# Kernel optimization log

Hardware: AMD Instinct MI355X
Metric: run time of the kernel (lower is better)

## Reference

```python
"""Hybrid chunk-causal streaming encoder trunk: DEPTH interleaved residual layers.

Layer i uses token mixer (i mod 2): 0 = Mamba-2 SSD mixer, 1 = differential attention.
Every layer is followed by a gated ConvFFN channel mixer. All sub-layers are pre-RMSNorm residual.

Inputs:
  x         (BATCH, SEQ, D_MODEL) float32  residual stream
  positions (BATCH, SEQ) int32             absolute frame positions (stream offset + index)
  plus per-layer parameters (see setup_inputs)
Output:
  (BATCH, SEQ, D_MODEL) float32
"""
import math
import jax, jax.numpy as jnp
from jax import lax

D_MODEL = 1024
BATCH = 8
SEQ = 2048
DEPTH = 4

CHUNK = 64
N_MIXERS = 2
N_SSD_LAYERS = (DEPTH + 1) // 2
N_ATTN_LAYERS = DEPTH // 2
EPS = 1e-6

SSD_EXPAND = 2
SSD_D_INNER = SSD_EXPAND * D_MODEL
SSD_HEAD_DIM = 64
SSD_HEADS = SSD_D_INNER // SSD_HEAD_DIM
SSD_GROUPS = 4
SSD_HEADS_PER_GROUP = SSD_HEADS // SSD_GROUPS
SSD_STATE = 128
SSD_CONV = 4
SSD_CONV_CH = SSD_D_INNER + 2 * SSD_GROUPS * SSD_STATE
SSD_IN = SSD_D_INNER + SSD_CONV_CH + SSD_HEADS

ATTN_HEADS = 8
ATTN_HEAD_DIM = D_MODEL // ATTN_HEADS // 2
ATTN_V_DIM = 2 * ATTN_HEAD_DIM
ATTN_IN = 3 * D_MODEL
ROPE_THETA = 500000.0
ROPE_DIM = ATTN_HEAD_DIM // 4
Q_BLOCK = 128

D_FF = 2816
FFN_CONV = 3


def rmsnorm(x, g):
    xf = x.astype(jnp.float32)
    y = xf * lax.rsqrt(jnp.mean(xf * xf, axis=-1, keepdims=True) + EPS)
    return (y * g).astype(x.dtype)


def causal_dwconv(x, w, b):
    k_width = w.shape[0]
    s = x.shape[1]
    xp = jnp.pad(x, ((0, 0), (k_width - 1, 0), (0, 0)))
    y = b
    for k in range(k_width):
        y = y + w[k] * xp[:, k:k + s]
    return y


def rope_tables(positions):
    inv_freq = ROPE_THETA ** (-jnp.arange(0, ROPE_DIM, 2, dtype=jnp.float32) / ROPE_DIM)
    ang = positions.astype(jnp.float32)[..., None] * inv_freq
    return jnp.cos(ang), jnp.sin(ang)


def apply_partial_rope(t, cos, sin):
    half = ROPE_DIM // 2
    c = cos[:, :, None, None, :]
    s = sin[:, :, None, None, :]
    tf = t.astype(jnp.float32)
    x1, x2, rest = tf[..., :half], tf[..., half:ROPE_DIM], tf[..., ROPE_DIM:]
    out = jnp.concatenate([x1 * c - x2 * s, x2 * c + x1 * s, rest], axis=-1)
    return out.astype(t.dtype)


def ssd_mixer(xn, in_w, conv_w, conv_b, dt_bias, a_log, d_skip, norm_g, out_w):
    b, s, _ = xn.shape
    nc = s // CHUNK
    G, R, P, N = SSD_GROUPS, SSD_HEADS_PER_GROUP, SSD_HEAD_DIM, SSD_STATE
    proj = xn @ in_w
    z = proj[..., :SSD_D_INNER]
    xbc = proj[..., SSD_D_INNER:SSD_D_INNER + SSD_CONV_CH]
    dt = proj[..., SSD_D_INNER + SSD_CONV_CH:]
    xbc = jax.nn.silu(causal_dwconv(xbc, conv_w, conv_b))
    xs = xbc[..., :SSD_D_INNER].reshape(b, nc, CHUNK, G, R, P)
    Bm = xbc[..., SSD_D_INNER:SSD_D_INNER + G * N].reshape(b, nc, CHUNK, G, N)
    Cm = xbc[..., SSD_D_INNER + G * N:].reshape(b, nc, CHUNK, G, N)
    dt = jax.nn.softplus(dt + dt_bias).reshape(b, nc, CHUNK, G, R)
    a = -jnp.exp(a_log).reshape(G, R)
    dA = (dt * a).transpose(0, 3, 4, 1, 2)
    x_dt = xs * dt[..., None]
    a_cs = jnp.cumsum(dA, axis=-1)
    seg = a_cs[..., :, None] - a_cs[..., None, :]
    tril = jnp.tril(jnp.ones((CHUNK, CHUNK), dtype=bool))
    lmat = jnp.where(tril, jnp.exp(jnp.where(tril, seg, -jnp.inf)), 0.0)
    cb = jnp.einsum("bclgn,bcsgn->bgcls", Cm, Bm)
    y_diag = jnp.einsum("bgrcls,bcsgrp->bclgrp", cb[:, :, None] * lmat, x_dt)
    decay = jnp.exp(a_cs[..., -1:] - a_cs)
    states = jnp.einsum("bclgn,bgrcl,bclgrp->cbgrpn", Bm, decay, x_dt)
    chunk_decay = jnp.exp(a_cs[..., -1]).transpose(3, 0, 1, 2)

    def step(h, inp):
        st, dec = inp
        return dec[..., None, None] * h + st, h

    _, h_in = lax.scan(step, jnp.zeros_like(states[0]), (states, chunk_decay))
    y_off = jnp.einsum("bclgn,cbgrpn,bgrcl->bclgrp", Cm, h_in, jnp.exp(a_cs))
    y = y_diag + y_off + xs * d_skip.reshape(G, R)[:, :, None]
    y = y.reshape(b, s, SSD_D_INNER)
    yg = (y * jax.nn.silu(z)).reshape(b, s, G, SSD_D_INNER // G)
    yg = rmsnorm(yg, 1.0).reshape(b, s, SSD_D_INNER) * norm_g
    return yg.astype(xn.dtype) @ out_w


def diff_attention(xn, cos, sin, in_w, q_norm_g, k_norm_g, lq1, lk1, lq2, lk2,
                   subln_g, out_w, lambda_init):
    b, s, _ = xn.shape
    H, HD = ATTN_HEADS, ATTN_HEAD_DIM
    proj = xn @ in_w
    q = proj[..., :D_MODEL].reshape(b, s, H, 2, HD)
    k = proj[..., D_MODEL:2 * D_MODEL].reshape(b, s, H, 2, HD)
    v = proj[..., 2 * D_MODEL:].reshape(b, s, H, ATTN_V_DIM)
    q = apply_partial_rope(rmsnorm(q, q_norm_g), cos, sin)
    k = apply_partial_rope(rmsnorm(k, k_norm_g), cos, sin)
    lam = (jnp.exp(jnp.sum(lq1.astype(jnp.float32) * lk1.astype(jnp.float32)))
           - jnp.exp(jnp.sum(lq2.astype(jnp.float32) * lk2.astype(jnp.float32)))
           + lambda_init)
    scale = 1.0 / math.sqrt(HD)
    outs = []
    for blk in range(s // Q_BLOCK):
        q0, q1 = blk * Q_BLOCK, (blk + 1) * Q_BLOCK
        qb = q[:, q0:q1]
        kc = k[:, :q1]
        vc = v[:, :q1]
        sc = jnp.einsum("bqhcd,bkhcd->bhcqk", qb, kc).astype(jnp.float32) * scale
        q_chunk = (q0 + jnp.arange(Q_BLOCK)) // CHUNK
        k_chunk = jnp.arange(q1) // CHUNK
        allowed = k_chunk[None, :] <= q_chunk[:, None]
        sc = jnp.where(allowed, sc, -jnp.inf)
        p = jax.nn.softmax(sc, axis=-1)
        attn = p[:, :, 0] - lam * p[:, :, 1]
        outs.append(jnp.einsum("bhqk,bkhe->bqhe", attn.astype(v.dtype), vc))
    o = jnp.concatenate(outs, axis=1)
    o = rmsnorm(o, subln_g) * (1.0 - lambda_init)
    return o.reshape(b, s, H * ATTN_V_DIM).astype(xn.dtype) @ out_w


def conv_ffn(xn, up_w, conv_w, conv_b, down_w):
    h = causal_dwconv(xn @ up_w, conv_w, conv_b)
    g, u = h[..., :D_FF], h[..., D_FF:]
    return (jax.nn.silu(g) * u) @ down_w


def setup_inputs(seed: int = 0) -> dict:
    key = jax.random.key(seed)
    ks = jax.random.split(key, 32)
    f32 = jnp.float32

    def nrm(k, shape, std):
        return jax.random.normal(k, shape, f32) * std

    def gain(k, shape):
        return 1.0 + 0.05 * jax.random.normal(k, shape, f32)

    out_scale = 1.0 / math.sqrt(2 * DEPTH)
    x = jax.random.normal(ks[0], (BATCH, SEQ, D_MODEL), f32)
    start = jax.random.randint(ks[1], (BATCH,), 0, 64) * CHUNK
    positions = (start[:, None] + jnp.arange(SEQ)[None, :]).astype(jnp.int32)
    dt0 = jnp.exp(jax.random.uniform(ks[6], (N_SSD_LAYERS, SSD_HEADS), f32,
                                     math.log(0.001), math.log(0.1)))
    return {
        "x": x,
        "positions": positions,
        "norm_mix_g": gain(ks[2], (DEPTH, D_MODEL)),
        "norm_ffn_g": gain(ks[3], (DEPTH, D_MODEL)),
        "ssd_in_w": nrm(ks[4], (N_SSD_LAYERS, D_MODEL, SSD_IN), D_MODEL ** -0.5),
        "ssd_conv_w": nrm(ks[5], (N_SSD_LAYERS, SSD_CONV, SSD_CONV_CH), SSD_CONV ** -0.5),
        "ssd_conv_b": nrm(ks[7], (N_SSD_LAYERS, SSD_CONV_CH), 0.02),
        "ssd_dt_bias": dt0 + jnp.log(-jnp.expm1(-dt0)),
        "ssd_a_log": jnp.log(jax.random.uniform(ks[8], (N_SSD_LAYERS, SSD_HEADS), f32, 1.0, 16.0)),
        "ssd_d": gain(ks[9], (N_SSD_LAYERS, SSD_HEADS)),
        "ssd_norm_g": gain(ks[10], (N_SSD_LAYERS, SSD_D_INNER)),
        "ssd_out_w": nrm(ks[11], (N_SSD_LAYERS, SSD_D_INNER, D_MODEL), SSD_D_INNER ** -0.5 * out_scale),
        "attn_in_w": nrm(ks[12], (N_ATTN_LAYERS, D_MODEL, ATTN_IN), D_MODEL ** -0.5),
        "attn_q_norm_g": gain(ks[13], (N_ATTN_LAYERS, ATTN_HEAD_DIM)),
        "attn_k_norm_g": gain(ks[14], (N_ATTN_LAYERS, ATTN_HEAD_DIM)),
        "attn_lq1": nrm(ks[15], (N_ATTN_LAYERS, ATTN_HEAD_DIM), 0.1),
        "attn_lk1": nrm(ks[16], (N_ATTN_LAYERS, ATTN_HEAD_DIM), 0.1),
        "attn_lq2": nrm(ks[17], (N_ATTN_LAYERS, ATTN_HEAD_DIM), 0.1),
        "attn_lk2": nrm(ks[18], (N_ATTN_LAYERS, ATTN_HEAD_DIM), 0.1),
        "attn_subln_g": gain(ks[19], (N_ATTN_LAYERS, ATTN_V_DIM)),
        "attn_out_w": nrm(ks[20], (N_ATTN_LAYERS, D_MODEL, D_MODEL), D_MODEL ** -0.5 * out_scale),
        "ffn_up_w": nrm(ks[21], (DEPTH, D_MODEL, 2 * D_FF), D_MODEL ** -0.5),
        "ffn_conv_w": nrm(ks[22], (DEPTH, FFN_CONV, 2 * D_FF), FFN_CONV ** -0.5),
        "ffn_conv_b": nrm(ks[23], (DEPTH, 2 * D_FF), 0.02),
        "ffn_down_w": nrm(ks[24], (DEPTH, D_FF, D_MODEL), D_FF ** -0.5 * out_scale),
    }


def reference(x, positions, norm_mix_g, norm_ffn_g,
              ssd_in_w, ssd_conv_w, ssd_conv_b, ssd_dt_bias, ssd_a_log, ssd_d,
              ssd_norm_g, ssd_out_w,
              attn_in_w, attn_q_norm_g, attn_k_norm_g, attn_lq1, attn_lk1,
              attn_lq2, attn_lk2, attn_subln_g, attn_out_w,
              ffn_up_w, ffn_conv_w, ffn_conv_b, ffn_down_w):
    cos, sin = rope_tables(positions)
    for i in range(DEPTH):
        j = i // N_MIXERS
        h = rmsnorm(x, norm_mix_g[i])
        if i % N_MIXERS == 0:
            x = x + ssd_mixer(h, ssd_in_w[j], ssd_conv_w[j], ssd_conv_b[j],
                              ssd_dt_bias[j], ssd_a_log[j], ssd_d[j],
                              ssd_norm_g[j], ssd_out_w[j])
        else:
            lambda_init = 0.8 - 0.6 * math.exp(-0.3 * i)
            x = x + diff_attention(h, cos, sin, attn_in_w[j], attn_q_norm_g[j],
                                   attn_k_norm_g[j], attn_lq1[j], attn_lk1[j],
                                   attn_lq2[j], attn_lk2[j], attn_subln_g[j],
                                   attn_out_w[j], lambda_init)
        h = rmsnorm(x, norm_ffn_g[i])
        x = x + conv_ffn(h, ffn_up_w[i], ffn_conv_w[i], ffn_conv_b[i], ffn_down_w[i])
    return x
```

## Files before the change

kernel.hip:

```cpp
#include <hip/hip_runtime.h>
#include <stdint.h>
#include <math.h>
#include <cstdio>
__device__ __forceinline__ int hw_lane_() { unsigned m = ~0u; asm volatile("" : "+s"(m)); return (int)__builtin_amdgcn_mbcnt_hi(m, __builtin_amdgcn_mbcnt_lo(m, 0u)); }
#define HW_LANE() hw_lane_()
template <int CTRL> __device__ __forceinline__ float xl_dpp(float v) { return __builtin_bit_cast(float, __builtin_amdgcn_mov_dpp(__builtin_bit_cast(int, v), CTRL, 0xF, 0xF, true)); }
__device__ __forceinline__ float xl_swap16_sum(float v) { const auto r = __builtin_amdgcn_permlane16_swap(__builtin_bit_cast(unsigned, v), __builtin_bit_cast(unsigned, v), false, false); const unsigned r0 = r[0], r1 = r[1]; return __builtin_bit_cast(float, r0) + __builtin_bit_cast(float, r1); }
__device__ __forceinline__ float xl_swap32_sum(float v) { const auto r = __builtin_amdgcn_permlane32_swap(__builtin_bit_cast(unsigned, v), __builtin_bit_cast(unsigned, v), false, false); const unsigned r0 = r[0], r1 = r[1]; return __builtin_bit_cast(float, r0) + __builtin_bit_cast(float, r1); }
__device__ __forceinline__ float xl_swap16_max(float v) { const auto r = __builtin_amdgcn_permlane16_swap(__builtin_bit_cast(unsigned, v), __builtin_bit_cast(unsigned, v), false, false); const unsigned r0 = r[0], r1 = r[1]; return fmaxf(__builtin_bit_cast(float, r0), __builtin_bit_cast(float, r1)); }
__device__ __forceinline__ float xl_swap32_max(float v) { const auto r = __builtin_amdgcn_permlane32_swap(__builtin_bit_cast(unsigned, v), __builtin_bit_cast(unsigned, v), false, false); const unsigned r0 = r[0], r1 = r[1]; return fmaxf(__builtin_bit_cast(float, r0), __builtin_bit_cast(float, r1)); }
__device__ __forceinline__ float xl_xor16(float v, bool odd16) { const auto r = __builtin_amdgcn_permlane16_swap(__builtin_bit_cast(unsigned, v), __builtin_bit_cast(unsigned, v), false, false); const unsigned r0 = r[0], r1 = r[1]; return __builtin_bit_cast(float, odd16 ? r0 : r1); }
__device__ __forceinline__ float xl_sum4(float v) { v += xl_dpp<0xB1>(v); v += xl_dpp<0x4E>(v); return v; }
__device__ __forceinline__ float xl_sum8(float v) { v = xl_sum4(v); v += xl_dpp<0x141>(v); return v; }
__device__ __forceinline__ float xl_sum16(float v) { v = xl_sum8(v); v += xl_dpp<0x140>(v); return v; }
__device__ __forceinline__ float xl_sum64(float v) { v = xl_sum16(v); v = xl_swap16_sum(v); return xl_swap32_sum(v); }
__device__ __forceinline__ float xl_max64(float v) { v = fmaxf(v, xl_dpp<0xB1>(v)); v = fmaxf(v, xl_dpp<0x4E>(v)); v = fmaxf(v, xl_dpp<0x141>(v)); v = fmaxf(v, xl_dpp<0x140>(v)); v = xl_swap16_max(v); return xl_swap32_max(v); }
__device__ __forceinline__ float xl_scan64(float v) {
    v += xl_dpp<0x111>(v); v += xl_dpp<0x112>(v); v += xl_dpp<0x114>(v); v += xl_dpp<0x118>(v);
    v += __builtin_bit_cast(float, __builtin_amdgcn_update_dpp(0, __builtin_bit_cast(int, v), 0x142, 0xA, 0xF, false));
    v += __builtin_bit_cast(float, __builtin_amdgcn_update_dpp(0, __builtin_bit_cast(int, v), 0x143, 0xC, 0xF, false));
    return v;
}
#ifndef PG8_SP2
#define PG8_SP2 1
#endif
namespace pg8 {
#define PG8_LAS __attribute__((address_space(3)))
typedef unsigned short bf16_t;
typedef short bf16x8 __attribute__((ext_vector_type(8)));
typedef float f32x4 __attribute__((ext_vector_type(4)));
typedef unsigned u32x4 __attribute__((ext_vector_type(4)));
typedef unsigned u32x2 __attribute__((ext_vector_type(2)));
constexpr int BM = 256, BK = 64, HALF = 128, HTB = HALF * BK * 2  , STAGE_BYTES = 8 * HTB, NXCD = 8, WGM = 8;

__host__ __device__ __forceinline__ int lds_byte(int r, int c) { const int st = (r >> 4) * 2 + (c >> 5), rr = r & 15, cc = c & 31, ob = rr * 64 + cc * 2; return st * 1024 + (ob ^ (((ob >> 9) & 1) << 5)); }
__host__ __device__ __forceinline__ void stage_rc(int b, int& R, int& C) { const int st = b / 1024, sb = b % 1024, swz = sb ^ (((sb >> 9) & 1) << 5); R = (st >> 1) * 16 + swz / 64; C = (st & 1) * 32 + (swz % 64) / 2; }
__host__ __device__ __forceinline__ int perm32(int rho) { const int n = rho >> 4, i = rho & 15; return 8 * (i >> 2) + 4 * n + (i & 3); }

struct Unit { int pm, pn; };
struct Gemm { const bf16_t* A; const bf16_t* Bt; int lda, K, a_stride, a_off; };

struct StaticOrder {
    int nM, nN, nwg, G, c;
    __host__ __device__ void init(int nM_, int nN_, int G_, int c_) { nM = nM_; nN = nN_; nwg = nM * nN; G = G_; c = c_; }
    __host__ __device__ bool next(int i, Unit& u) const {
        const long L = (long)i * G + c; if (L >= nwg) return false;
        int wgid = (int)L; { const int q = nwg / NXCD, r = nwg % NXCD, xcd = wgid % NXCD, off = wgid / NXCD; wgid = (xcd < r ? xcd * (q + 1) : r * (q + 1) + (xcd - r) * q) + off; }
        const int nig = WGM * nN, gid = wgid / nig, fm = gid * WGM, gsz = (nM - fm) < WGM ? (nM - fm) : WGM;
        u.pm = fm + ((wgid % nig) % gsz); u.pn = (wgid % nig) / gsz; return true;
    }
};

__device__ __forceinline__ unsigned cvt_pk_bf16(float lo, float hi) { unsigned r; asm volatile("v_cvt_pk_bf16_f32 %0, %1, %2" : "=v"(r) : "v"(lo), "v"(hi)); return r; }

template <class Epi, class Sched>
__device__ __forceinline__ void gemm_phase(PG8_LAS unsigned char* lds, PG8_LAS unsigned char* elds, const Gemm g, const Sched& S, const Epi& E, const int wave_s) {
    int tid = wave_s * 64 + HW_LANE(); asm volatile("" : "+v"(tid));
    const int wid = __builtin_amdgcn_readfirstlane(tid >> 6), lane = tid & 63, wr = wid >> 2, wc = wid & 3, fr = lane & 15, fq = lane >> 4;
    const int K = g.K, nt = K / BK, lda = g.lda;
    unsigned voffA[2], voffB[2]; int aoff, boff;
#define PG8_LANECONST() do { int t_ = wave_s * 64 + HW_LANE(); asm volatile("" : "+v"(t_)); const int fr_ = t_ & 15, fq_ = (t_ >> 4) & 3; \
        _Pragma("unroll") for (int i = 0; i < 2; ++i) { int R, C; stage_rc(t_ * 16 + i * 8192, R, C); const int Rb = Epi::PERM ? ((R & ~31) + perm32(R & 31)) : R; \
            const int Ra = Epi::ROWIL ? ((R & ~63) | ((R & 15) << 2) | ((R >> 4) & 3)) : R;     \
            voffA[i] = (unsigned)(Ra * lda + C) * 2u; voffB[i] = (unsigned)(Rb * K + C) * 2u; } \
        aoff = lds_byte(wr * 64 + fr_, fq_ * 8); boff = lds_byte(wc * 32 + fr_, fq_ * 8); } while (0)
    PG8_LANECONST();
    const size_t kstep = (size_t)(BK * 2);
    const size_t hstepA = (size_t)HALF * lda * 2, hstepB = (size_t)HALF * K * 2;
    const size_t tstepB = 2 * hstepB;
    const unsigned ldsw = (unsigned)wid * 1024u;
#define PG8_SA(b, h) (((b) * 2 + (h)) * HTB)
#define PG8_SB(b, h) ((4 + (b) * 2 + (h)) * HTB)
#define PG8_STAGE(bufoff, gbase, voff) do { _Pragma("unroll") for (int _i = 0; _i < 2; ++_i) \
        __builtin_amdgcn_global_load_lds((const unsigned*)((const char*)(gbase) + (voff)[_i]), (PG8_LAS unsigned*)(lds + (bufoff) + ldsw + _i * 8192), 16, 0, 0); } while (0)
#define PG8_LDA(dst, b, h) do { _Pragma("unroll") for (int m = 0; m < 4; ++m) _Pragma("unroll") for (int k = 0; k < 2; ++k) dst[m][k] = *(const PG8_LAS bf16x8*)(lds + PG8_SA(b, h) + aoff + m * 2048 + k * 1024); } while (0)
#define PG8_LDB(dst, b, h) do { _Pragma("unroll") for (int n = 0; n < 2; ++n) _Pragma("unroll") for (int k = 0; k < 2; ++k) dst[n][k] = *(const PG8_LAS bf16x8*)(lds + PG8_SB(b, h) + boff + n * 2048 + k * 1024); } while (0)
#define PG8_MMA(ai, bj, At, Bt) do { __builtin_amdgcn_s_setprio(1); _Pragma("unroll") for (int m = 0; m < 4; ++m) _Pragma("unroll") for (int n = 0; n < 2; ++n) _Pragma("unroll") for (int k = 0; k < 2; ++k) \
        acc[ai][bj][m][n] = __builtin_amdgcn_mfma_f32_16x16x32_bf16(Bt[n][k], At[m][k], acc[ai][bj][m][n], 0, 0, 0); __builtin_amdgcn_s_setprio(0); } while (0)
#define PG8_WAIT_V(n) asm volatile("s_waitcnt vmcnt(" #n ")" ::: "memory")
#define PG8_WAIT_L(n) asm volatile("s_waitcnt lgkmcnt(" #n ")" ::: "memory")
#define PG8_BAR __builtin_amdgcn_s_barrier()
#define PG8_SCHED __builtin_amdgcn_sched_barrier(0)
    Unit cur, nxt; int ui = 0;
    if (!S.next(0, cur)) return;
    if constexpr (Epi::KGROUP) E.unit_begin(cur, elds, wave_s);
    float zf = 0.f; if constexpr (!Epi::KGROUP) asm volatile("" : "+v"(zf));
    f32x4 acc[2][2][4][2];
#pragma unroll
    for (int a = 0; a < 2; ++a)
#pragma unroll
        for (int b = 0; b < 2; ++b)
#pragma unroll
            for (int m = 0; m < 4; ++m)
#pragma unroll
                for (int n = 0; n < 2; ++n) acc[a][b][m][n] = (f32x4){zf, zf, zf, zf};
    bf16x8 At[4][2], B0[2][2], B1[2][2];
    const char* cA = (const char*)g.A + ((long)cur.pm * g.a_stride + g.a_off) * (long)lda * 2; const char* cB = (const char*)g.Bt + (size_t)cur.pn * tstepB;
#if PG8_SP2
    PG8_STAGE(PG8_SB(0, 0), cB, voffB); PG8_STAGE(PG8_SB(0, 1), cB + hstepB, voffB); PG8_STAGE(PG8_SA(0, 0), cA, voffA); PG8_STAGE(PG8_SA(0, 1), cA + hstepA, voffA);
    if (wr == 1) PG8_BAR;
    PG8_WAIT_V(2); PG8_BAR;
    PG8_STAGE(PG8_SB(1, 0), cB + kstep, voffB); PG8_STAGE(PG8_SA(1, 0), cA + kstep, voffA); PG8_STAGE(PG8_SB(1, 1), cB + hstepB + kstep, voffB);
    PG8_WAIT_V(6); PG8_BAR;
#else
    PG8_STAGE(PG8_SB(0, 0), cB, voffB); PG8_STAGE(PG8_SA(0, 0), cA, voffA); PG8_STAGE(PG8_SB(0, 1), cB + hstepB, voffB); PG8_STAGE(PG8_SA(0, 1), cA + hstepA, voffA);
    if (wr == 1) PG8_BAR;
    PG8_WAIT_V(4); PG8_BAR;
    PG8_STAGE(PG8_SB(1, 0), cB + kstep, voffB); PG8_STAGE(PG8_SA(1, 0), cA + kstep, voffA); PG8_STAGE(PG8_SB(1, 1), cB + hstepB + kstep, voffB);
    PG8_WAIT_V(6); PG8_BAR;
#endif
    for (;;) {
        const bool has_next = S.next(ui + 1, nxt);
        const char* nA = has_next ? (const char*)g.A + ((long)nxt.pm * g.a_stride + g.a_off) * (long)lda * 2 : cA; const char* nB = has_next ? (const char*)g.Bt + (size_t)nxt.pn * tstepB : cB;
        for (int t = 0; t < nt; t += 2) {
            const bool last = (t == nt - 2);
            const char* a1 = cA + (size_t)(t + 1) * kstep;
            const char* a2 = last ? nA : cA + (size_t)(t + 2) * kstep; const char* b2 = last ? nB : cB + (size_t)(t + 2) * kstep;
            const char* a3 = a2 + kstep; const char* b3 = b2 + kstep;
            if constexpr (Epi::KGROUP) { if (t > 0 && (t & 7) == 0) E.kgroup(acc, t >> 3, wr, elds); }
#if PG8_SP2
            PG8_LDB(B0, 0, 0); PG8_LDB(B1, 0, 1); PG8_SCHED; PG8_LDA(At, 0, 0); PG8_STAGE(PG8_SA(1, 1), a1 + hstepA, voffA);
            PG8_WAIT_V(8); PG8_WAIT_L(0); PG8_BAR; PG8_MMA(0, 0, At, B0); PG8_MMA(0, 1, At, B1); PG8_BAR; PG8_SCHED;
            PG8_LDA(At, 0, 1); PG8_STAGE(PG8_SB(0, 0), b2, voffB); PG8_STAGE(PG8_SB(0, 1), b2 + hstepB, voffB); PG8_STAGE(PG8_SA(0, 0), a2, voffA);
            PG8_WAIT_V(8); PG8_WAIT_L(0); PG8_BAR; PG8_MMA(1, 0, At, B0); PG8_MMA(1, 1, At, B1); PG8_BAR; PG8_SCHED;
            PG8_LDB(B0, 1, 0); PG8_LDB(B1, 1, 1); PG8_SCHED; PG8_LDA(At, 1, 0); PG8_STAGE(PG8_SA(0, 1), a2 + hstepA, voffA);
            PG8_WAIT_V(8); PG8_WAIT_L(0); PG8_BAR; PG8_MMA(0, 0, At, B0); PG8_MMA(0, 1, At, B1); PG8_BAR; PG8_SCHED;
            PG8_LDA(At, 1, 1); PG8_STAGE(PG8_SB(1, 0), b3, voffB); PG8_STAGE(PG8_SB(1, 1), b3 + hstepB, voffB); PG8_STAGE(PG8_SA(1, 0), a3, voffA);
            PG8_WAIT_V(8); PG8_WAIT_L(0); PG8_BAR; PG8_MMA(1, 0, At, B0); PG8_MMA(1, 1, At, B1); PG8_BAR; PG8_SCHED;
#else
            PG8_LDB(B0, 0, 0); PG8_SCHED; PG8_LDA(At, 0, 0); PG8_STAGE(PG8_SA(1, 1), a1 + hstepA, voffA);
            PG8_WAIT_L(8); PG8_BAR; PG8_WAIT_L(0); PG8_MMA(0, 0, At, B0); PG8_BAR; PG8_SCHED;
            PG8_LDB(B1, 0, 1); PG8_STAGE(PG8_SB(0, 0), b2, voffB);
            PG8_BAR; PG8_WAIT_L(0); PG8_MMA(0, 1, At, B1); PG8_BAR;
            PG8_LDA(At, 0, 1); PG8_STAGE(PG8_SA(0, 0), a2, voffA);
            PG8_BAR; PG8_WAIT_L(0); PG8_MMA(1, 0, At, B0); PG8_BAR; PG8_SCHED;
            PG8_STAGE(PG8_SB(0, 1), b2 + hstepB, voffB);
            PG8_WAIT_V(6); PG8_BAR; PG8_MMA(1, 1, At, B1); PG8_BAR;
            PG8_LDB(B0, 1, 0); PG8_SCHED; PG8_LDA(At, 1, 0); PG8_STAGE(PG8_SA(0, 1), a2 + hstepA, voffA);
            PG8_WAIT_L(8); PG8_BAR; PG8_WAIT_L(0); PG8_MMA(0, 0, At, B0); PG8_BAR; PG8_SCHED;
            PG8_LDB(B1, 1, 1); PG8_STAGE(PG8_SB(1, 0), b3, voffB);
            PG8_BAR; PG8_WAIT_L(0); PG8_MMA(0, 1, At, B1); PG8_BAR;
            PG8_LDA(At, 1, 1); PG8_STAGE(PG8_SA(1, 0), a3, voffA);
            PG8_BAR; PG8_WAIT_L(0); PG8_MMA(1, 0, At, B0); PG8_BAR; PG8_SCHED;
            PG8_STAGE(PG8_SB(1, 1), b3 + hstepB, voffB);
            PG8_WAIT_V(6); PG8_BAR; PG8_MMA(1, 1, At, B1); PG8_BAR;
#endif
        }
        if (wr == 0) PG8_BAR;
        E(acc, cur, wr, wc, elds);
        if (!has_next) break;
#pragma unroll
        for (int a = 0; a < 2; ++a)
#pragma unroll
            for (int b = 0; b < 2; ++b)
#pragma unroll
                for (int m = 0; m < 4; ++m)
#pragma unroll
                    for (int n = 0; n < 2; ++n) acc[a][b][m][n] = (f32x4){zf, zf, zf, zf};
        cur = nxt; cA = nA; cB = nB; ++ui;
        if constexpr (Epi::KGROUP) E.unit_begin(cur, elds, wave_s);
        PG8_LANECONST();
        if (wr == 1) PG8_BAR;
    }
    PG8_WAIT_V(0);
    PG8_BAR;
#undef PG8_LANECONST
#undef PG8_SA
#undef PG8_SB
#undef PG8_STAGE
#undef PG8_LDA
#undef PG8_LDB
#undef PG8_MMA
}
}
namespace epi {
using pg8::f32x4; using pg8::u32x4; using pg8::u32x2; using pg8::bf16_t; using pg8::Unit; using pg8::cvt_pk_bf16;
constexpr int MROWS = 16384, DMODEL = 1024;
constexpr float EPS = 1e-6f;
#define EPI_LAS __attribute__((address_space(3)))

__device__ __forceinline__ float row_rstd(const float* ssq, int row) {
    const f32x4 a = *(const f32x4*)(ssq + (size_t)row * 4);
    const float s = (a[0] + a[1]) + (a[2] + a[3]);
    return 1.0f / sqrtf(s * (1.0f / DMODEL) + EPS);
}
template <int MSTEP> __device__ __forceinline__ void rstd8(const float* ssq, int row0, bool clamp, float (&rs)[2][4]) {
    f32x4 p[2][4];
#pragma unroll
    for (int ai = 0; ai < 2; ++ai)
#pragma unroll
        for (int m = 0; m < 4; ++m) { int row = row0 + ai * 128 + m * MSTEP; if (clamp) row = row < 0 ? 0 : (row >= MROWS ? MROWS - 1 : row); p[ai][m] = *(const f32x4*)(ssq + (size_t)row * 4); }
#pragma unroll
    for (int ai = 0; ai < 2; ++ai)
#pragma unroll
        for (int m = 0; m < 4; ++m) { const f32x4 a = p[ai][m]; rs[ai][m] = 1.0f / sqrtf(((a[0] + a[1]) + (a[2] + a[3])) * (1.0f / DMODEL) + EPS); }
}
template <int CTRL> __device__ __forceinline__ float dppf(float old, float src) {
    return __builtin_bit_cast(float, __builtin_amdgcn_update_dpp(__builtin_bit_cast(int, old), __builtin_bit_cast(int, src), CTRL, 0xF, 0xF, false));
}
template <int CTRL> __device__ __forceinline__ float dppa(float src) {
    return __builtin_bit_cast(float, __builtin_amdgcn_mov_dpp(__builtin_bit_cast(int, src), CTRL, 0xF, 0xF, true));
}
__device__ __forceinline__ f32x4 silu4(f32x4 v) {
    const f32x4 t = v * (-1.4426950408889634f); f32x4 e;
#pragma unroll
    for (int i = 0; i < 4; ++i) e[i] = __builtin_amdgcn_exp2f(t[i]);
    e = e + 1.0f;
#pragma unroll
    for (int i = 0; i < 4; ++i) e[i] = __builtin_amdgcn_rcpf(e[i]);
    return v * e;
}
template <int CTRL> __device__ __forceinline__ float dppz(float src) {
    return __builtin_bit_cast(float, __builtin_amdgcn_update_dpp(0, __builtin_bit_cast(int, src), CTRL, 0xF, 0xF, true));
}
__device__ __forceinline__ float silu_fast(float v) { return v * __builtin_amdgcn_rcpf(1.0f + __builtin_amdgcn_exp2f(-1.4426950408889634f * v)); }

#ifndef RES_LO
#define RES_LO 1
#endif
template <int MODE  > struct EpiResidual {
    static constexpr bool PERM = true, ROWIL = false, KGROUP = false;
    const float* xin_f32; float* xout_f32; bf16_t* xh; bf16_t* xl; float* ssq; int dry;
    __device__ __forceinline__ void operator()(f32x4 (&acc)[2][2][4][2], const Unit& u, int wr, int wc, EPI_LAS unsigned char* elds) const {
        int fr, fq; { int t_ = HW_LANE(); asm volatile("" : "+v"(t_)); fr = t_ & 15; fq = (t_ >> 4) & 3; }
        EPI_LAS float* P = (EPI_LAS float*)elds;
        const int col0 = u.pn * 256 + wc * 32 + 8 * fq;
#pragma unroll
        for (int ai = 0; ai < 2; ++ai) {
            u32x4 xa[4][2], xb_[4][2];
#pragma unroll
            for (int m = 0; m < 4; ++m)
#pragma unroll
                for (int bj = 0; bj < 2; ++bj) {
                    const size_t o = (size_t)(u.pm * 256 + ai * 128 + wr * 64 + m * 16 + fr) * DMODEL + col0 + bj * 128;
                    if (MODE == 1) { xa[m][bj] = *(const u32x4*)(xin_f32 + o); xb_[m][bj] = *(const u32x4*)(xin_f32 + o + 4); }
                    else { xa[m][bj] = *(const u32x4*)(xh + o); xb_[m][bj] = RES_LO ? *(const u32x4*)(xl + o) : (u32x4){0u, 0u, 0u, 0u}; }
                }
#pragma unroll
            for (int m = 0; m < 4; ++m) {
                const int row = u.pm * 256 + ai * 128 + wr * 64 + m * 16 + fr;
                float s = 0.f;
#pragma unroll
                for (int bj = 0; bj < 2; ++bj) {
                    const size_t o = (size_t)row * DMODEL + col0 + bj * 128;
                    f32x4 v0, v1;
                    if (MODE == 1) { v0 = __builtin_bit_cast(f32x4, xa[m][bj]); v1 = __builtin_bit_cast(f32x4, xb_[m][bj]); }
                    else {
#pragma unroll
                        for (int i = 0; i < 2; ++i) {
                            v0[2 * i] = __builtin_bit_cast(float, xa[m][bj][i] << 16) + __builtin_bit_cast(float, xb_[m][bj][i] << 16);
                            v0[2 * i + 1] = __builtin_bit_cast(float, xa[m][bj][i] & 0xffff0000u) + __builtin_bit_cast(float, xb_[m][bj][i] & 0xffff0000u);
                            v1[2 * i] = __builtin_bit_cast(float, xa[m][bj][2 + i] << 16) + __builtin_bit_cast(float, xb_[m][bj][2 + i] << 16);
                            v1[2 * i + 1] = __builtin_bit_cast(float, xa[m][bj][2 + i] & 0xffff0000u) + __builtin_bit_cast(float, xb_[m][bj][2 + i] & 0xffff0000u);
                        }
                    }
                    v0 = v0 + acc[ai][bj][m][0]; v1 = v1 + acc[ai][bj][m][1];
                    s += ((v0[0] * v0[0] + v0[1] * v0[1]) + (v0[2] * v0[2] + v0[3] * v0[3])) + ((v1[0] * v1[0] + v1[1] * v1[1]) + (v1[2] * v1[2] + v1[3] * v1[3]));
                    if (MODE == 2) { if (!dry) { *(f32x4*)(xout_f32 + o) = v0; *(f32x4*)(xout_f32 + o + 4) = v1; } }
                    else {
                        u32x4 h; h.x = cvt_pk_bf16(v0[0], v0[1]); h.y = cvt_pk_bf16(v0[2], v0[3]); h.z = cvt_pk_bf16(v1[0], v1[1]); h.w = cvt_pk_bf16(v1[2], v1[3]);
                        u32x4 l;
                        l.x = cvt_pk_bf16(v0[0] - __builtin_bit_cast(float, h.x << 16), v0[1] - __builtin_bit_cast(float, h.x & 0xffff0000u));
                        l.y = cvt_pk_bf16(v0[2] - __builtin_bit_cast(float, h.y << 16), v0[3] - __builtin_bit_cast(float, h.y & 0xffff0000u));
                        l.z = cvt_pk_bf16(v1[0] - __builtin_bit_cast(float, h.z << 16), v1[1] - __builtin_bit_cast(float, h.z & 0xffff0000u));
                        l.w = cvt_pk_bf16(v1[2] - __builtin_bit_cast(float, h.w << 16), v1[3] - __builtin_bit_cast(float, h.w & 0xffff0000u));
                        if (!dry) { *(u32x4*)(xh + o) = h; if (RES_LO) *(u32x4*)(xl + o) = l; }
                    }
                }
                s = xl_swap32_sum(xl_swap16_sum(s));
                if (fq == 0) P[(ai * 128 + wr * 64 + m * 16 + fr) * 4 + wc] = s;
            }
            asm volatile("" ::: "memory");
        }
        asm volatile("s_waitcnt lgkmcnt(0)" ::: "memory"); __builtin_amdgcn_s_barrier(); asm volatile("" ::: "memory");
        { const int t = (wr * 4 + wc) * 64 + fq * 16 + fr; if (t < 256) { const f32x4 p = *(const EPI_LAS f32x4*)(P + t * 4); ssq[(size_t)(u.pm * 256 + t) * 4 + u.pn] = (p[0] + p[1]) + (p[2] + p[3]); } }
        asm volatile("s_waitcnt lgkmcnt(0)" ::: "memory"); __builtin_amdgcn_s_barrier(); asm volatile("" ::: "memory");
    }
};

template <int MODE> struct EpiResidualG {
    static constexpr bool PERM = true, ROWIL = false, KGROUP = true;
    const float* xin_f32; bf16_t* xh; bf16_t* xl; float* ssq; const float* ssqp; int dry;
    __device__ __forceinline__ void unit_begin(const Unit& u, EPI_LAS unsigned char* elds, int wave_s) const {
        int t = wave_s * 64 + HW_LANE(); asm volatile("" : "+v"(t));
        if (t < 256) {
            const f32x4* p = (const f32x4*)(ssqp + (size_t)(u.pm * 256 + t) * 32);
            float r[4];
#pragma unroll
            for (int g = 0; g < 4; ++g) { const f32x4 a = p[2 * g], b = p[2 * g + 1]; r[g] = 1.0f / sqrtf((((a[0] + a[1]) + (a[2] + a[3])) + ((b[0] + b[1]) + (b[2] + b[3]))) * (1.0f / 512.0f) + EPS); }
            *(EPI_LAS f32x4*)(elds + 4096 + t * 16) = (f32x4){r[0] / r[1], r[1] / r[2], r[2] / r[3], r[3]};
        }
    }
    __device__ __forceinline__ void kgroup(f32x4 (&acc)[2][2][4][2], int g, int wr, EPI_LAS unsigned char* elds) const {
        int fr; { int t_ = HW_LANE(); asm volatile("" : "+v"(t_)); fr = t_ & 15; }
        const EPI_LAS float* RG = (const EPI_LAS float*)(elds + 4096) + (g - 1);
#pragma unroll
        for (int ai = 0; ai < 2; ++ai)
#pragma unroll
            for (int m = 0; m < 4; ++m) {
                const float f = RG[(ai * 128 + wr * 64 + m * 16 + fr) * 4];
#pragma unroll
                for (int bj = 0; bj < 2; ++bj) { acc[ai][bj][m][0] *= f; acc[ai][bj][m][1] *= f; }
            }
    }
    __device__ __forceinline__ void operator()(f32x4 (&acc)[2][2][4][2], const Unit& u, int wr, int wc, EPI_LAS unsigned char* elds) const {
        kgroup(acc, 4, wr, elds);
        const EpiResidual<MODE> R{xin_f32, nullptr, xh, xl, ssq, dry};
        R(acc, u, wr, wc, elds);
    }
};

struct EpiSsdIn {
    static constexpr bool PERM = true, ROWIL = false, KGROUP = false;
    bf16_t* proj; float* dt; const float* dtbias; const float* ssq;
    __device__ __forceinline__ void operator()(f32x4 (&acc)[2][2][4][2], const Unit& u, int wr, int wc, EPI_LAS unsigned char*) const {
        int fr, fq; { int t_ = HW_LANE(); asm volatile("" : "+v"(t_)); fr = t_ & 15; fq = (t_ >> 4) & 3; }
        float rsv[2][4]; rstd8<16>(ssq, u.pm * 256 + wr * 64 + fr, false, rsv);
#pragma unroll
        for (int ai = 0; ai < 2; ++ai)
#pragma unroll
            for (int m = 0; m < 4; ++m) {
                const int row = u.pm * 256 + ai * 128 + wr * 64 + m * 16 + fr;
                const float rs = rsv[ai][m];
                if (u.pn < 20) {
#pragma unroll
                    for (int bj = 0; bj < 2; ++bj) {
                        const f32x4 v0 = acc[ai][bj][m][0] * rs, v1 = acc[ai][bj][m][1] * rs;
                        u32x4 w; w.x = cvt_pk_bf16(v0[0], v0[1]); w.y = cvt_pk_bf16(v0[2], v0[3]); w.z = cvt_pk_bf16(v1[0], v1[1]); w.w = cvt_pk_bf16(v1[2], v1[3]);
                        *(u32x4*)(proj + (size_t)row * 5120 + u.pn * 256 + bj * 128 + wc * 32 + 8 * fq) = w;
                    }
                } else if (wc == 0) {
#pragma unroll
                    for (int n = 0; n < 2; ++n) {
                        const int c = 8 * fq + 4 * n;
                        const f32x4 b = *(const f32x4*)(dtbias + c);
                        f32x4 v = acc[ai][0][m][n] * rs + b, o;
#pragma unroll
                        for (int e = 0; e < 4; ++e) o[e] = fmaxf(v[e], 0.f) + log1pf(expf(-fabsf(v[e])));
                        *(f32x4*)(dt + (size_t)row * 32 + c) = o;
                    }
                }
            }
    }
};

struct EpiQKV {
    static constexpr bool PERM = true, ROWIL = false, KGROUP = false;
    bf16_t* proj; const float* ssq; const float* qg; const float* kg; const float* rope;
    __device__ __forceinline__ void operator()(f32x4 (&acc)[2][2][4][2], const Unit& u, int wr, int wc, EPI_LAS unsigned char* elds) const {
        int fr, fq; { int t_ = HW_LANE(); asm volatile("" : "+v"(t_)); fr = t_ & 15; fq = (t_ >> 4) & 3; }
        EPI_LAS float* P = (EPI_LAS float*)elds;
        EPI_LAS f32x4* RT = (EPI_LAS f32x4*)(elds + 8192);
        const bool isqk = u.pn < 8;
        f32x4 rp_[2];
        const int t_id = (wr * 4 + wc) * 64 + fq * 16 + fr;
        if (isqk) {
#pragma unroll
            for (int i = 0; i < 2; ++i) rp_[i] = *(const f32x4*)(rope + (size_t)u.pm * 256 * 16 + (size_t)(t_id * 2 + i) * 4);
        }
        float rsv[2][4]; rstd8<16>(ssq, u.pm * 256 + wr * 64 + fr, false, rsv);
#pragma unroll
        for (int ai = 0; ai < 2; ++ai)
#pragma unroll
            for (int m = 0; m < 4; ++m) {
                const int trow = ai * 128 + wr * 64 + m * 16 + fr;
                const float rs = rsv[ai][m];
#pragma unroll
                for (int bj = 0; bj < 2; ++bj) {
                    acc[ai][bj][m][0] *= rs; acc[ai][bj][m][1] *= rs;
                    if (isqk) {
                        const f32x4 a = acc[ai][bj][m][0], b = acc[ai][bj][m][1];
                        float s = ((a[0] * a[0] + a[1] * a[1]) + (a[2] * a[2] + a[3] * a[3])) + ((b[0] * b[0] + b[1] * b[1]) + (b[2] * b[2] + b[3] * b[3]));
                        s = xl_swap32_sum(xl_swap16_sum(s));
                        if (fq == 0) P[trow * 8 + bj * 4 + wc] = s;
                    }
                }
            }
        if (isqk) { RT[t_id * 2] = rp_[0]; RT[t_id * 2 + 1] = rp_[1]; }
        if (isqk) {
            asm volatile("s_waitcnt lgkmcnt(0)" ::: "memory"); __builtin_amdgcn_s_barrier(); asm volatile("" ::: "memory");
            const float* g = (u.pn < 4) ? qg : kg;
            const int d0 = 32 * (wc & 1) + 8 * fq;
            const f32x4 g0 = *(const f32x4*)(g + d0), g1 = *(const f32x4*)(g + d0 + 4);
            const float qs = (u.pn < 4) ? (1.4426950408889634f * 0.125f) : 1.0f;
            const bool dorope = (wc & 1) == 0;
#pragma unroll
            for (int ai = 0; ai < 2; ++ai)
#pragma unroll
                for (int m = 0; m < 4; ++m) {
                    const int trow = ai * 128 + wr * 64 + m * 16 + fr;
                    const int row = u.pm * 256 + trow;
                    f32x4 c0 = {1.f, 1.f, 1.f, 1.f}, c1 = c0, s0 = {0.f, 0.f, 0.f, 0.f}, s1 = s0;
                    if (dorope && fq < 2) {
                        c0 = RT[trow * 4 + 0]; c1 = RT[trow * 4 + 1]; s0 = RT[trow * 4 + 2]; s1 = RT[trow * 4 + 3];
                        if (fq == 0) { s0 = -s0; s1 = -s1; }
                    }
#pragma unroll
                    for (int bj = 0; bj < 2; ++bj) {
                        const float tot = P[trow * 8 + bj * 4 + wc] + P[trow * 8 + bj * 4 + (wc ^ 1)];
                        const float nr = qs / sqrtf(tot * (1.0f / 64.0f) + EPS);
                        f32x4 v0 = acc[ai][bj][m][0] * g0 * nr, v1 = acc[ai][bj][m][1] * g1 * nr;
                        if (dorope) {
                            f32x4 o0, o1;
#pragma unroll
                            for (int e = 0; e < 4; ++e) { o0[e] = xl_xor16(v0[e], (fq & 1) != 0); o1[e] = xl_xor16(v1[e], (fq & 1) != 0); }
                            v0 = v0 * c0 + o0 * s0; v1 = v1 * c1 + o1 * s1;
                        }
                        u32x4 w; w.x = cvt_pk_bf16(v0[0], v0[1]); w.y = cvt_pk_bf16(v0[2], v0[3]); w.z = cvt_pk_bf16(v1[0], v1[1]); w.w = cvt_pk_bf16(v1[2], v1[3]);
                        *(u32x4*)(proj + (size_t)row * 3072 + u.pn * 256 + bj * 128 + wc * 32 + 8 * fq) = w;
                    }
                    asm volatile("" ::: "memory");
                }
            asm volatile("s_waitcnt lgkmcnt(0)" ::: "memory"); __builtin_amdgcn_s_barrier(); asm volatile("" ::: "memory");
        } else {
#pragma unroll
            for (int ai = 0; ai < 2; ++ai)
#pragma unroll
                for (int m = 0; m < 4; ++m) {
                    const int row = u.pm * 256 + ai * 128 + wr * 64 + m * 16 + fr;
#pragma unroll
                    for (int bj = 0; bj < 2; ++bj) {
                        const f32x4 v0 = acc[ai][bj][m][0], v1 = acc[ai][bj][m][1];
                        u32x4 w; w.x = cvt_pk_bf16(v0[0], v0[1]); w.y = cvt_pk_bf16(v0[2], v0[3]); w.z = cvt_pk_bf16(v1[0], v1[1]); w.w = cvt_pk_bf16(v1[2], v1[3]);
                        *(u32x4*)(proj + (size_t)row * 3072 + u.pn * 256 + bj * 128 + wc * 32 + 8 * fq) = w;
                    }
                }
        }
    }
};

struct EpiSsdConv {
    static constexpr bool PERM = true, ROWIL = true, KGROUP = false;
    bf16_t* zp; bf16_t* xbc; float* dt; const float* ssq; const float* cp;
    template <bool MASK>
    __device__ __forceinline__ void conv_body(f32x4 (&acc)[2][2][4][2], const Unit& u, int wr, int wc, int fr, int fq, const EPI_LAS f32x4* hb, int R0) const {
        bf16_t* const obase = (u.pn < 8) ? zp + u.pn * 256 : xbc + (u.pn - 8) * 256;
        const int old_ = (u.pn < 8) ? 2048 : 3072;
#pragma unroll
        for (int bj = 0; bj < 2; ++bj) {
            u32x2 keep[2][4];
#pragma unroll
            for (int n = 0; n < 2; ++n) {
                const int tc = bj * 128 + wc * 32 + 8 * fq + 4 * n;
                const EPI_LAS float* pt = (const EPI_LAS float*)((const EPI_LAS unsigned char*)hb + 12288) + tc;
                const f32x4 bb = *(const EPI_LAS f32x4*)pt, w0 = *(const EPI_LAS f32x4*)(pt + 256), w1 = *(const EPI_LAS f32x4*)(pt + 512), w2 = *(const EPI_LAS f32x4*)(pt + 768), w3 = *(const EPI_LAS f32x4*)(pt + 1024);
#pragma unroll
                for (int ai = 0; ai < 2; ++ai) {
                    f32x4 h1 = {0.f, 0.f, 0.f, 0.f}, h2 = h1, h3 = h1;
                    const int pwr = wr ^ 1, pai = (wr == 1) ? ai : ai - 1;
                    if (pai >= 0 && fr == 0) { const int idx = (((pwr * 2 + pai) * 4 + wc) * 3 * 4 + fq) * 4 + bj * 2 + n;
                        h1 = hb[idx]; h2 = hb[idx + 16]; h3 = hb[idx + 32]; }
                    const f32x4 v0 = acc[ai][bj][0][n], v1 = acc[ai][bj][1][n], v2 = acc[ai][bj][2][n], v3 = acc[ai][bj][3][n];
                    f32x4 p1, p2, p3;
#pragma unroll
                    for (int e = 0; e < 4; ++e) { p1[e] = dppf<0x111>(h1[e], v1[e]); p2[e] = dppf<0x111>(h2[e], v2[e]); p3[e] = dppf<0x111>(h3[e], v3[e]); }
#pragma unroll
                    for (int m = 0; m < 4; ++m) {
                        const int trow = ai * 128 + wr * 64 + 4 * fr + m, row = R0 + trow;
                        const f32x4 cv = (m == 0) ? v0 : (m == 1) ? v1 : (m == 2) ? v2 : v3;
                        f32x4 x1 = (m == 0) ? p3 : (m == 1) ? v0 : (m == 2) ? v1 : v2;
                        f32x4 x2 = (m == 0) ? p2 : (m == 1) ? p3 : (m == 2) ? v0 : v1;
                        f32x4 x3 = (m == 0) ? p1 : (m == 1) ? p2 : (m == 2) ? p3 : v0;
                        if (MASK) { const int ts = row & 2047; const f32x4 z4 = {0.f, 0.f, 0.f, 0.f}; if (ts < 1) x1 = z4; if (ts < 2) x2 = z4; if (ts < 3) x3 = z4; }
                        const bool valid = trow >= 3 && row < MROWS;
                        const f32x4 o = silu4(bb + w0 * x3 + w1 * x2 + w2 * x1 + w3 * cv);
                        if (n == 0) { keep[ai][m].x = cvt_pk_bf16(o[0], o[1]); keep[ai][m].y = cvt_pk_bf16(o[2], o[3]); }
                        else if (valid) {
                            u32x4 w; w.x = keep[ai][m].x; w.y = keep[ai][m].y; w.z = cvt_pk_bf16(o[0], o[1]); w.w = cvt_pk_bf16(o[2], o[3]);
                            *(u32x4*)(obase + (size_t)row * old_ + tc - 4) = w;
                        }
                    }
                    asm volatile("" ::: "memory");
                }
            }
        }
    }
    __device__ __forceinline__ void operator()(f32x4 (&acc)[2][2][4][2], const Unit& u, int wr, int wc, EPI_LAS unsigned char* elds) const {
        int fr, fq; { int t_ = HW_LANE(); asm volatile("" : "+v"(t_)); fr = t_ & 15; fq = (t_ >> 4) & 3; }
        const int R0 = u.pm * 253 - 3;
        EPI_LAS f32x4* hb = (EPI_LAS f32x4*)elds;
        const int t_id = (wr * 4 + wc) * 64 + fq * 16 + fr;
        f32x4 pld = {0.f, 0.f, 0.f, 0.f};
        if (t_id < 320) pld = *(const f32x4*)(cp + (size_t)(t_id >> 6) * 5376 + u.pn * 256 + (t_id & 63) * 4);
        { float rsv[2][4]; rstd8<1>(ssq, R0 + wr * 64 + 4 * fr, true, rsv);
#pragma unroll
          for (int ai = 0; ai < 2; ++ai)
#pragma unroll
            for (int m = 0; m < 4; ++m)
#pragma unroll
                for (int bj = 0; bj < 2; ++bj) { acc[ai][bj][m][0] *= rsv[ai][m]; acc[ai][bj][m][1] *= rsv[ai][m]; } }
        if (t_id < 320) *(EPI_LAS f32x4*)((EPI_LAS unsigned char*)hb + 12288 + t_id * 16) = pld;
        if (u.pn == 20) {
            if (wc == 0) {
#pragma unroll
                for (int ai = 0; ai < 2; ++ai)
#pragma unroll
                    for (int m = 0; m < 4; ++m) {
                        const int trow = ai * 128 + wr * 64 + 4 * fr + m, row = R0 + trow;
                        if (trow >= 3 && row < MROWS) {
#pragma unroll
                            for (int n = 0; n < 2; ++n) {
                                const int c = 8 * fq + 4 * n;
                                const f32x4 b = *(const f32x4*)(cp + 20 * 256 + c);
                                f32x4 v = acc[ai][0][m][n] + b, o;
#pragma unroll
                                for (int e = 0; e < 4; ++e) o[e] = fmaxf(v[e], 0.f) + log1pf(expf(-fabsf(v[e])));
                                *(f32x4*)(dt + (size_t)row * 32 + c) = o;
                            }
                        }
                    }
            }
            return;
        }
        if (fr == 15) {
#pragma unroll
            for (int ai = 0; ai < 2; ++ai)
#pragma unroll
                for (int m = 1; m < 4; ++m) {
                    const int idx = ((((wr * 2 + ai) * 4 + wc) * 3 + (m - 1)) * 4 + fq) * 4;
                    hb[idx + 0] = acc[ai][0][m][0]; hb[idx + 1] = acc[ai][0][m][1]; hb[idx + 2] = acc[ai][1][m][0]; hb[idx + 3] = acc[ai][1][m][1];
                }
        }
        asm volatile("s_waitcnt lgkmcnt(0)" ::: "memory"); __builtin_amdgcn_s_barrier(); asm volatile("" ::: "memory");
        const int tf = (u.pm * 253) & 2047;
        if (tf <= 2 || tf + 252 >= 2048) conv_body<true>(acc, u, wr, wc, fr, fq, hb, R0); else conv_body<false>(acc, u, wr, wc, fr, fq, hb, R0);
        asm volatile("s_waitcnt lgkmcnt(0)" ::: "memory"); __builtin_amdgcn_s_barrier(); asm volatile("" ::: "memory");
    }
};

struct EpiConvGate {
    static constexpr bool PERM = true, ROWIL = true, KGROUP = false;
    bf16_t* H; const float* ssq; const float* cw; const float* cb; int dry;
    template <bool MASK>
    __device__ __forceinline__ void body(f32x4 (&acc)[2][2][4][2], const Unit& u, int wr, int wc, int fr, int fq, const EPI_LAS f32x4* hb, int R0) const {
        constexpr int DFF = 2816;
        u32x2 keep[2][4];
#pragma unroll
        for (int n = 0; n < 2; ++n) {
            const int ch = u.pn * 128 + wc * 32 + 8 * fq + 4 * n;
            const EPI_LAS float* pt = (const EPI_LAS float*)((const EPI_LAS unsigned char*)hb + 8192) + wc * 32 + 8 * fq + 4 * n;
            const f32x4 bg = *(const EPI_LAS f32x4*)pt, bu = *(const EPI_LAS f32x4*)(pt + 128);
            const f32x4 w0g = *(const EPI_LAS f32x4*)(pt + 256), w0u = *(const EPI_LAS f32x4*)(pt + 384), w1g = *(const EPI_LAS f32x4*)(pt + 512), w1u = *(const EPI_LAS f32x4*)(pt + 640), w2g = *(const EPI_LAS f32x4*)(pt + 768), w2u = *(const EPI_LAS f32x4*)(pt + 896);
#pragma unroll
            for (int ai = 0; ai < 2; ++ai) {
                f32x4 hg2 = {0.f, 0.f, 0.f, 0.f}, hg3 = hg2, hu2 = hg2, hu3 = hg2;
                const int pwr = wr ^ 1, pai = (wr == 1) ? ai : ai - 1;
                if (pai >= 0 && fr == 0) { const int idx = (((pwr * 2 + pai) * 4 + wc) * 2 * 4 + fq) * 4;
                    hg2 = hb[idx + n]; hu2 = hb[idx + 2 + n]; hg3 = hb[idx + 16 + n]; hu3 = hb[idx + 16 + 2 + n]; }
                const f32x4 g0 = acc[ai][0][0][n], g1_ = acc[ai][0][1][n], g2_ = acc[ai][0][2][n], g3_ = acc[ai][0][3][n];
                const f32x4 u0 = acc[ai][1][0][n], u1_ = acc[ai][1][1][n], u2_ = acc[ai][1][2][n], u3_ = acc[ai][1][3][n];
                f32x4 pg2, pg3, pu2, pu3;
#pragma unroll
                for (int e = 0; e < 4; ++e) { pg2[e] = dppf<0x111>(hg2[e], g2_[e]); pg3[e] = dppf<0x111>(hg3[e], g3_[e]); pu2[e] = dppf<0x111>(hu2[e], u2_[e]); pu3[e] = dppf<0x111>(hu3[e], u3_[e]); }
#pragma unroll
                for (int m = 0; m < 4; ++m) {
                    const int trow = ai * 128 + wr * 64 + 4 * fr + m, row = R0 + trow;
                    const f32x4 cg = (m == 0) ? g0 : (m == 1) ? g1_ : (m == 2) ? g2_ : g3_, cu = (m == 0) ? u0 : (m == 1) ? u1_ : (m == 2) ? u2_ : u3_;
                    f32x4 xg1 = (m == 0) ? pg3 : (m == 1) ? g0 : (m == 2) ? g1_ : g2_, xg2 = (m == 0) ? pg2 : (m == 1) ? pg3 : (m == 2) ? g0 : g1_;
                    f32x4 xu1 = (m == 0) ? pu3 : (m == 1) ? u0 : (m == 2) ? u1_ : u2_, xu2 = (m == 0) ? pu2 : (m == 1) ? pu3 : (m == 2) ? u0 : u1_;
                    if (MASK) { const int ts = row & 2047; const f32x4 z4 = {0.f, 0.f, 0.f, 0.f}; if (ts < 1) { xg1 = z4; xu1 = z4; } if (ts < 2) { xg2 = z4; xu2 = z4; } }
                    const f32x4 gv = bg + w0g * xg2 + w1g * xg1 + w2g * cg;
                    const f32x4 uv = bu + w0u * xu2 + w1u * xu1 + w2u * cu;
                    const f32x4 o = silu4(gv) * uv;
                    if (n == 0) { keep[ai][m].x = cvt_pk_bf16(o[0], o[1]); keep[ai][m].y = cvt_pk_bf16(o[2], o[3]); }
                    else if (trow >= 2 && row < MROWS) {
                        u32x4 w; w.x = keep[ai][m].x; w.y = keep[ai][m].y; w.z = cvt_pk_bf16(o[0], o[1]); w.w = cvt_pk_bf16(o[2], o[3]);
                        asm volatile("" :: "v"(w.x), "v"(w.y), "v"(w.z), "v"(w.w));
                        if (!dry) *(u32x4*)(H + (size_t)row * DFF + ch - 4) = w;
                    }
                }
                asm volatile("" ::: "memory");
            }
        }
    }
    __device__ __forceinline__ void operator()(f32x4 (&acc)[2][2][4][2], const Unit& u, int wr, int wc, EPI_LAS unsigned char* elds) const {
        int fr, fq; { int t_ = HW_LANE(); asm volatile("" : "+v"(t_)); fr = t_ & 15; fq = (t_ >> 4) & 3; }
        const int R0 = u.pm * 254 - 2;
        EPI_LAS f32x4* hb = (EPI_LAS f32x4*)elds;
        const int t_id = (wr * 4 + wc) * 64 + fq * 16 + fr;
        f32x4 pld = {0.f, 0.f, 0.f, 0.f};
        if (t_id < 256) { const int k = t_id >> 5, c = u.pn * 128 + (t_id & 31) * 4; pld = *(const f32x4*)((k < 2 ? cb + k * 2816 : cw + (size_t)(k - 2) * 2816) + c); }
        { float rsv[2][4]; rstd8<1>(ssq, R0 + wr * 64 + 4 * fr, true, rsv);
#pragma unroll
          for (int ai = 0; ai < 2; ++ai)
#pragma unroll
            for (int m = 0; m < 4; ++m)
#pragma unroll
                for (int bj = 0; bj < 2; ++bj) { acc[ai][bj][m][0] *= rsv[ai][m]; acc[ai][bj][m][1] *= rsv[ai][m]; } }
        if (t_id < 256) *(EPI_LAS f32x4*)((EPI_LAS unsigned char*)hb + 8192 + t_id * 16) = pld;
        if (fr == 15) {
#pragma unroll
            for (int ai = 0; ai < 2; ++ai)
#pragma unroll
                for (int m = 2; m < 4; ++m) {
                    const int idx = ((((wr * 2 + ai) * 4 + wc) * 2 + (m - 2)) * 4 + fq) * 4;
                    hb[idx + 0] = acc[ai][0][m][0]; hb[idx + 1] = acc[ai][0][m][1]; hb[idx + 2] = acc[ai][1][m][0]; hb[idx + 3] = acc[ai][1][m][1];
                }
        }
        asm volatile("s_waitcnt lgkmcnt(0)" ::: "memory"); __builtin_amdgcn_s_barrier(); asm volatile("" ::: "memory");
        const int tf = (u.pm * 254) & 2047;
        if (dry < 2) { if (tf <= 1 || tf + 253 >= 2048) body<true>(acc, u, wr, wc, fr, fq, hb, R0); else body<false>(acc, u, wr, wc, fr, fq, hb, R0); }
        asm volatile("s_waitcnt lgkmcnt(0)" ::: "memory"); __builtin_amdgcn_s_barrier(); asm volatile("" ::: "memory");
    }
};
}
namespace attn {
using pg8::bf16_t; using pg8::bf16x8; using pg8::f32x4; using pg8::u32x4;
typedef float f32x16 __attribute__((ext_vector_type(16)));
typedef short s16x4 __attribute__((ext_vector_type(4)));
#define AT_LAS __attribute__((address_space(3)))
constexpr int LD = 3072, SEQ = 2048;
constexpr int KT_BYTES = 16384, VT_BYTES = 16384, STG = KT_BYTES + VT_BYTES;
constexpr int L_X = 0;
constexpr int L_WSF = 2 * STG;
constexpr int L_OST = L_WSF + 8 * 256;
constexpr int LDS_BYTES = L_OST + 4 * 8192;
__device__ __forceinline__ int crow(int r, int hi) { return (r & 3) + 8 * (r >> 2) + 4 * hi; }
__device__ __forceinline__ unsigned cvtpk(float lo, float hi) { typedef float f2 __attribute__((ext_vector_type(2))); typedef __bf16 b2 __attribute__((ext_vector_type(2))); f2 v = {lo, hi}; b2 b = __builtin_convertvector(v, b2); return __builtin_bit_cast(unsigned, b); }
__device__ __forceinline__ s16x4 vtr(const AT_LAS char* p) { typedef short v4 __attribute__((ext_vector_type(4))); return __builtin_bit_cast(s16x4, __builtin_amdgcn_ds_read_tr16_b64_v4i16((AT_LAS v4*)p)); }

struct Params { bf16_t* qkv; float mb; float lam; int dry; };

__device__ __forceinline__ void unit(const Params& P, int b, int h, int blk, AT_LAS char* lds, const int wave_s) {
    int tid = wave_s * 64 + HW_LANE(); asm volatile("" : "+v"(tid));
    const int lane = tid & 63, r32 = lane & 31, hi = lane >> 5;
    const int wid = __builtin_amdgcn_readfirstlane(tid >> 6), comp = wid >> 2, w4 = wid & 3;
    const size_t rowb = (size_t)b * SEQ;
    const int q0 = blk * 128;
    const int nt = 2 * blk + 2, my_nt = 2 * blk + (w4 >> 1) + 1;
    const bf16_t* Kg = P.qkv + rowb * LD + 1024 + h * 128;
    const bf16_t* Vg = P.qkv + rowb * LD + 2048 + h * 128;
    u32x4 kreg[2], vreg[2];
    int kdst[2], vdst[2];
#pragma unroll
    for (int i = 0; i < 2; ++i) {
        const int p = tid + 512 * i, key = p >> 4, c16 = p & 15;
        kdst[i] = key * 256 + ((c16 ^ (key & 15)) << 4);
        vdst[i] = KT_BYTES + (c16 >> 2) * 4096 + (key >> 4) * 1024 + ((key >> 3) & 1) * 512 + (key & 7) * 64 + (c16 & 3) * 16;
    }
#define AT_LOAD(t) do { _Pragma("unroll") for (int i = 0; i < 2; ++i) { const int p = tid + 512 * i, key = p >> 4, c16 = p & 15; const size_t go = (size_t)((t) * 64 + key) * LD + c16 * 8; \
        kreg[i] = *(const u32x4*)(Kg + go); vreg[i] = *(const u32x4*)(Vg + go); } } while (0)
#define AT_STORE(s) do { _Pragma("unroll") for (int i = 0; i < 2; ++i) { *(AT_LAS u32x4*)(lds + (s) * STG + kdst[i]) = kreg[i]; *(AT_LAS u32x4*)(lds + (s) * STG + vdst[i]) = vreg[i]; } } while (0)
    AT_LOAD(0);
    bf16x8 qr[4];
    {
        const bf16_t* Qw = P.qkv + (rowb + q0 + w4 * 32 + r32) * LD + h * 128 + comp * 64 + hi * 8;
#pragma unroll
        for (int d0 = 0; d0 < 4; ++d0) qr[d0] = *(const bf16x8*)(Qw + d0 * 16);
    }
    AT_STORE(0);
    __syncthreads();
    f32x16 o[4];
#pragma unroll
    for (int i = 0; i < 4; ++i)
#pragma unroll
        for (int r = 0; r < 16; ++r) o[i][r] = 0.f;
    float lsum = 0.f;
    f32x16 negm;
#pragma unroll
    for (int r = 0; r < 16; ++r) negm[r] = -P.mb;
    const int kbase = r32 * 256, ksw = r32 & 15;
    const int vbase = KT_BYTES + ((lane >> 4) & 1) * 32 + (lane & 3) * 8 + (4 * hi + ((lane & 15) >> 2)) * 64;
    for (int t = 0; t < nt; ++t) {
        const int s = t & 1;
        if (t + 1 < nt) AT_LOAD(t + 1);
        if (t < my_nt) {
            const AT_LAS char* st = lds + s * STG;
            bf16x8 kf[8];
#pragma unroll
            for (int d0 = 0; d0 < 4; ++d0) {
                const int ch = comp * 8 + 2 * d0 + hi;
                kf[2 * d0] = *(const AT_LAS bf16x8*)(st + kbase + ((ch ^ ksw) << 4));
                kf[2 * d0 + 1] = *(const AT_LAS bf16x8*)(st + kbase + 32 * 256 + ((ch ^ ksw) << 4));
            }
            s16x4 vlo[2][4], vhi[2][4];
#define AT_VLOAD(bk, buf) do { _Pragma("unroll") for (int ks = 0; ks < 4; ++ks) { vlo[buf][ks] = vtr(st + vbase + (bk) * 4096 + ks * 1024); vhi[buf][ks] = vtr(st + vbase + (bk) * 4096 + ks * 1024 + 512); } } while (0)
            AT_VLOAD(0, 0);
            __builtin_amdgcn_sched_barrier(0);
            f32x16 p0 = negm, p1 = negm;
#pragma unroll
            for (int d0 = 0; d0 < 4; ++d0) {
                p0 = __builtin_amdgcn_mfma_f32_32x32x16_bf16(kf[2 * d0], qr[d0], p0, 0, 0, 0);
                p1 = __builtin_amdgcn_mfma_f32_32x32x16_bf16(kf[2 * d0 + 1], qr[d0], p1, 0, 0, 0);
            }
            __builtin_amdgcn_sched_barrier(0);
            AT_VLOAD(1, 1);
            __builtin_amdgcn_sched_barrier(0);
            float sacc0 = 0.f, sacc1 = 0.f;
#pragma unroll
            for (int r = 0; r < 16; ++r) { p0[r] = __builtin_amdgcn_exp2f(p0[r]); p1[r] = __builtin_amdgcn_exp2f(p1[r]); sacc0 += p0[r]; sacc1 += p1[r]; }
            lsum += sacc0 + sacc1;
            u32x4 pw[4];
#pragma unroll
            for (int j = 0; j < 4; ++j) { pw[0][j] = cvtpk(p0[2 * j], p0[2 * j + 1]); pw[1][j] = cvtpk(p0[8 + 2 * j], p0[8 + 2 * j + 1]); pw[2][j] = cvtpk(p1[2 * j], p1[2 * j + 1]); pw[3][j] = cvtpk(p1[8 + 2 * j], p1[8 + 2 * j + 1]); }
#define AT_PV(bk, buf) do { _Pragma("unroll") for (int ks = 0; ks < 4; ++ks) { \
                const bf16x8 vf = {vlo[buf][ks][0], vlo[buf][ks][1], vlo[buf][ks][2], vlo[buf][ks][3], vhi[buf][ks][0], vhi[buf][ks][1], vhi[buf][ks][2], vhi[buf][ks][3]}; \
                o[bk] = __builtin_amdgcn_mfma_f32_32x32x16_bf16(__builtin_bit_cast(bf16x8, pw[ks]), vf, o[bk], 0, 0, 0); } } while (0)
            __builtin_amdgcn_sched_barrier(0);
            AT_PV(0, 0); __builtin_amdgcn_sched_barrier(0); AT_VLOAD(2, 0); __builtin_amdgcn_sched_barrier(0);
            AT_PV(1, 1); __builtin_amdgcn_sched_barrier(0); AT_VLOAD(3, 1); __builtin_amdgcn_sched_barrier(0);
            AT_PV(2, 0);
            AT_PV(3, 1);
#undef AT_VLOAD
#undef AT_PV
        }
        if (t + 1 < nt) AT_STORE(s ^ 1);
        __syncthreads();
    }
    lsum = xl_swap32_sum(lsum);
    AT_LAS float* wsf = (AT_LAS float*)(lds + L_WSF) + wid * 64;
    if (hi == 0) wsf[r32] = lsum;
    asm volatile("s_waitcnt lgkmcnt(0)" ::: "memory");
    float rl[16];
    const float sc = comp ? P.lam : 1.0f;
#pragma unroll
    for (int r = 0; r < 16; ++r) rl[r] = sc * __builtin_amdgcn_rcpf(wsf[crow(r, hi)]);
    AT_LAS float* X = (AT_LAS float*)(lds + L_X) + w4 * 4096 + lane;
    if (comp == 1) {
#pragma unroll
        for (int bk = 0; bk < 4; ++bk)
#pragma unroll
            for (int r = 0; r < 16; ++r) X[(bk * 16 + r) * 64] = o[bk][r] * rl[r];
    }
    __syncthreads();
    if (comp == 0) {
        float ss[16];
#pragma unroll
        for (int r = 0; r < 16; ++r) ss[r] = 0.f;
#pragma unroll
        for (int bk = 0; bk < 4; ++bk)
#pragma unroll
            for (int r = 0; r < 16; ++r) { const float v = o[bk][r] * rl[r] - X[(bk * 16 + r) * 64]; o[bk][r] = v; ss[r] += v * v; }
#pragma unroll
        for (int r = 0; r < 16; ++r) {
            float s = ss[r];
            s = xl_swap16_sum(xl_sum16(s));
            ss[r] = 1.0f / sqrtf(s * (1.0f / 128.0f) + 1e-6f);
        }
        AT_LAS bf16_t* stg = (AT_LAS bf16_t*)(lds + L_OST) + w4 * 4096;
#pragma unroll
        for (int bk = 0; bk < 4; ++bk)
#pragma unroll
            for (int r = 0; r < 16; ++r) { const float v = o[bk][r] * ss[r]; stg[crow(r, hi) * 128 + bk * 32 + r32] = (bf16_t)(cvtpk(v, 0.f) & 0xffffu); }
        asm volatile("s_waitcnt lgkmcnt(0)" ::: "memory");
        bf16_t* Ow = P.qkv + (rowb + q0 + w4 * 32) * LD + h * 128;
#pragma unroll
        for (int i = 0; i < 8; ++i) { const int row = i * 4 + (lane >> 4), c = lane & 15; const u32x4 v = *(const AT_LAS u32x4*)(stg + row * 128 + c * 8); if (!P.dry) *(u32x4*)(Ow + (size_t)row * LD + c * 8) = v; }
    }
    __syncthreads();
#undef AT_LOAD
#undef AT_STORE
}
}
namespace scan {
using pg8::bf16_t; using pg8::bf16x8; using pg8::f32x4; using pg8::u32x4; using pg8::u32x2;
typedef float f32x16 __attribute__((ext_vector_type(16)));
#define SC_LAS __attribute__((address_space(3)))
#define SC_BAR() do { asm volatile("s_waitcnt lgkmcnt(0)" ::: "memory"); __builtin_amdgcn_s_barrier(); asm volatile("" ::: "memory"); } while (0)
constexpr int SEQ = 2048, CH = 64;
constexpr int L_C = 0;
constexpr int L_B = 16384;
constexpr int L_XD = 32768;
constexpr int L_XW = 40960;
constexpr int L_G = 49152;
constexpr int L_H = 57344;
constexpr int L_Y = 73728;
constexpr int L_S = L_Y + 64 * 68 * 4;
constexpr int LDS_BYTES = L_S + 32 * 1024;
__device__ __forceinline__ unsigned cvtpk(float lo, float hi) { typedef float f2 __attribute__((ext_vector_type(2))); typedef __bf16 b2 __attribute__((ext_vector_type(2))); f2 v = {lo, hi}; b2 b = __builtin_convertvector(v, b2); return __builtin_bit_cast(unsigned, b); }
typedef short s16x4 __attribute__((ext_vector_type(4)));
__device__ __forceinline__ s16x4 vtr(const SC_LAS char* p) { typedef short v4 __attribute__((ext_vector_type(4))); return __builtin_bit_cast(s16x4, __builtin_amdgcn_ds_read_tr16_b64_v4i16((SC_LAS v4*)p)); }
__device__ __forceinline__ float lo16(unsigned w) { return __builtin_bit_cast(float, w << 16); }
__device__ __forceinline__ float hi16(unsigned w) { return __builtin_bit_cast(float, w & 0xffff0000u); }
__device__ __forceinline__ int img_off(int l) { return (l >> 4) * 1024 + ((l >> 3) & 1) * 512 + (l & 7) * 64; }

struct Params { const bf16_t* xbc; bf16_t* zp; const float* dt; const float* a_log; const float* dskip; float* ssqp; int dry; };

__device__ __forceinline__ void unit(const Params& P, int b, int h, SC_LAS char* lds, const int wave_s) {
    int tid = wave_s * 64 + HW_LANE(); asm volatile("" : "+v"(tid));
    const int wid = __builtin_amdgcn_readfirstlane(tid >> 6);
    const int g = h >> 3;
    const size_t rowb = (size_t)b * SEQ;
    const float a_h = -expf(P.a_log[h]), dsk = P.dskip[h];
    unsigned zu = 0u; asm volatile("" : "+v"(zu));
    {
        const int lane_ = tid & 63;
#pragma unroll
        for (int q = 0; q < 4; ++q) {
            const int cc = wid * 4 + q;
            const float dtv = P.dt[(rowb + cc * 64 + lane_) * 32 + h];
            float acs = dtv * a_h;
            acs = xl_scan64(acs);
            const float last = __builtin_bit_cast(float, __builtin_amdgcn_readlane(__builtin_bit_cast(int, acs), 63));
            SC_LAS float* sc = (SC_LAS float*)(lds + L_S) + cc * 256;
            sc[lane_] = dtv; sc[64 + lane_] = acs; sc[128 + lane_] = __expf(last - acs); sc[192 + lane_] = __expf(acs);
        }
    }
    for (int i = tid; i < 16384 / 16; i += 512) *(SC_LAS u32x4*)(lds + L_H + i * 16) = (u32x4){zu, zu, zu, zu};
    f32x16 hacc0, hacc1;
#pragma unroll
    for (int r = 0; r < 16; ++r) { hacc0[r] = 0.f; hacc1[r] = 0.f; }
    const int tid0 = tid;
    u32x4 xr, zr, br[2], cr[2];
#define SC_LOAD(t0_, XR, ZR) do { const int t_ = tid0; const size_t r1 = rowb + (t0_) + (t_ >> 3); \
        XR = *(const u32x4*)(P.xbc + r1 * 3072 + h * 64 + (t_ & 7) * 8); ZR = *(const u32x4*)(P.zp + r1 * 2048 + h * 64 + (t_ & 7) * 8); \
        _Pragma("unroll") for (int i = 0; i < 2; ++i) { const int p_ = t_ + 512 * i; const size_t r2 = rowb + (t0_) + (p_ >> 4); \
            br[i] = *(const u32x4*)(P.xbc + r2 * 3072 + 2048 + g * 128 + (p_ & 15) * 8); cr[i] = *(const u32x4*)(P.xbc + r2 * 3072 + 2560 + g * 128 + (p_ & 15) * 8); } } while (0)
    SC_LOAD(0, xr, zr);
    __syncthreads();
    for (int c = 0; c < SEQ / CH; ++c) {
        const int t0 = c * CH;
        int tid = tid0; asm volatile("" : "+v"(tid));
        const int lane = tid & 63, r32 = lane & 31, hi = lane >> 5, fr = lane & 15, fq = lane >> 4;
        const int orow = tid >> 3, ocg = tid & 7;
        SC_LAS float* s_dt = (SC_LAS float*)(lds + L_S) + c * 256; SC_LAS float* s_acs = s_dt + 64; SC_LAS float* s_dec = s_dt + 128; SC_LAS float* s_ea = s_dt + 192;
        {
            const float d = s_dt[orow], dd = d * s_dec[orow];
            u32x4 w1, w2;
#pragma unroll
            for (int i = 0; i < 4; ++i) { const float a = lo16(xr[i]), bq = hi16(xr[i]); w1[i] = cvtpk(a * d, bq * d); w2[i] = cvtpk(a * dd, bq * dd); }
            const int off = (ocg >> 2) * 4096 + img_off(orow) + (ocg & 3) * 16;
            *(SC_LAS u32x4*)(lds + L_XD + off) = w1; *(SC_LAS u32x4*)(lds + L_XW + off) = w2;
#pragma unroll
            for (int i = 0; i < 2; ++i) { const int p = tid + 512 * i, l = p >> 4, c16 = p & 15;
                *(SC_LAS u32x4*)(lds + L_B + (c16 >> 2) * 4096 + img_off(l) + (c16 & 3) * 16) = br[i];
                *(SC_LAS u32x4*)(lds + L_C + l * 256 + ((c16 ^ (l & 15)) << 4)) = cr[i]; }
        }
        const u32x4 xcur = xr, zcur = zr;
        if (c + 1 < SEQ / CH) SC_LOAD(t0 + CH, xr, zr);
        SC_BAR();
        f32x16 yacc;
#pragma unroll
        for (int r = 0; r < 16; ++r) yacc[r] = 0.f;
        const int yli = (wid >> 1) & 1, ypi = wid & 1;
        if (wid < 3) {
            const int si = (wid == 2) ? 1 : 0, li = (wid == 0) ? 0 : 1;
            const int srow = 32 * si + r32, lrow = 32 * li + r32;
            f32x16 cb;
#pragma unroll
            for (int r = 0; r < 16; ++r) cb[r] = 0.f;
            bf16x8 fa[8], fb[8];
#pragma unroll
            for (int ks = 0; ks < 8; ++ks) {
                const int chk = 2 * ks + hi;
                fa[ks] = *(const SC_LAS bf16x8*)(lds + L_B + (chk >> 2) * 4096 + img_off(srow) + (chk & 3) * 16);
                fb[ks] = *(const SC_LAS bf16x8*)(lds + L_C + lrow * 256 + ((chk ^ (lrow & 15)) << 4));
            }
            __builtin_amdgcn_sched_barrier(0);
#pragma unroll
            for (int ks = 0; ks < 8; ++ks) cb = __builtin_amdgcn_mfma_f32_32x32x16_bf16(fa[ks], fb[ks], cb, 0, 0, 0);
            const float al = s_acs[lrow];
#pragma unroll
            for (int q4 = 0; q4 < 4; ++q4) {
                const int s0 = 32 * si + 8 * q4 + 4 * hi;
                float gv[4];
#pragma unroll
                for (int e = 0; e < 4; ++e) { const int sidx = s0 + e; gv[e] = (sidx <= lrow) ? cb[4 * q4 + e] * __expf(al - s_acs[sidx]) : 0.f; }
                u32x2 w; w.x = cvtpk(gv[0], gv[1]); w.y = cvtpk(gv[2], gv[3]);
                *(SC_LAS u32x2*)(lds + L_G + lrow * 128 + (((s0 >> 3) ^ (lrow & 7)) << 4) + (s0 & 7) * 2) = w;
            }
        } else if (wid >= 4) {
            const int lrow = 32 * yli + r32, prow = 32 * ypi + r32;
            bf16x8 fa[8], fb[8];
#pragma unroll
            for (int ks = 0; ks < 8; ++ks) {
                const int chk = 2 * ks + hi;
                fa[ks] = *(const SC_LAS bf16x8*)(lds + L_C + lrow * 256 + ((chk ^ (lrow & 15)) << 4));
                fb[ks] = *(const SC_LAS bf16x8*)(lds + L_H + prow * 256 + ((chk ^ (prow & 15)) << 4));
            }
            __builtin_amdgcn_sched_barrier(0);
#pragma unroll
            for (int ks = 0; ks < 8; ++ks) yacc = __builtin_amdgcn_mfma_f32_32x32x16_bf16(fa[ks], fb[ks], yacc, 0, 0, 0);
        }
        SC_BAR();
        if (wid >= 4) {
#pragma unroll
            for (int r = 0; r < 16; ++r) yacc[r] *= s_ea[32 * yli + (r & 3) + 8 * (r >> 2) + 4 * hi];
            const int lrow = 32 * yli + r32;
            const int tbn = ((lane >> 4) & 1) * 32 + (lane & 3) * 8 + hi * 512 + ((lane & 15) >> 2) * 64;
            bf16x8 ga[4]; s16x4 xb0[4], xb1[4];
#pragma unroll
            for (int ks = 0; ks < 4; ++ks) {
                const int chk = 2 * ks + hi;
                ga[ks] = *(const SC_LAS bf16x8*)(lds + L_G + lrow * 128 + ((chk ^ (lrow & 7)) << 4));
                xb0[ks] = vtr(lds + L_XD + ypi * 4096 + ks * 1024 + tbn); xb1[ks] = vtr(lds + L_XD + ypi * 4096 + ks * 1024 + tbn + 256);
            }
            __builtin_amdgcn_sched_barrier(0);
#pragma unroll
            for (int ks = 0; ks < 4; ++ks) {
                if (ks < 2 * (yli + 1)) {
                    const bf16x8 bb = {xb0[ks][0], xb0[ks][1], xb0[ks][2], xb0[ks][3], xb1[ks][0], xb1[ks][1], xb1[ks][2], xb1[ks][3]};
                    yacc = __builtin_amdgcn_mfma_f32_32x32x16_bf16(ga[ks], bb, yacc, 0, 0, 0);
                }
            }
#pragma unroll
            for (int r = 0; r < 16; ++r) ((SC_LAS float*)(lds + L_Y))[(32 * yli + (r & 3) + 8 * (r >> 2) + 4 * hi) * 68 + 32 * ypi + r32] = yacc[r];
        } else {
            const float cd = __expf(s_acs[63]);
#pragma unroll
            for (int r = 0; r < 16; ++r) { hacc0[r] *= cd; hacc1[r] *= cd; }
            const int tb = ((lane >> 4) & 1) * 32 + (lane & 3) * 8 + (4 * hi + ((lane & 15) >> 2)) * 64;
            s16x4 a0[4], a1[4], b0[4], b1[4], c0[4], c1[4];
#pragma unroll
            for (int ks = 0; ks < 4; ++ks) {
                a0[ks] = vtr(lds + L_B + wid * 4096 + ks * 1024 + tb); a1[ks] = vtr(lds + L_B + wid * 4096 + ks * 1024 + 512 + tb);
                b0[ks] = vtr(lds + L_XW + ks * 1024 + tb); b1[ks] = vtr(lds + L_XW + ks * 1024 + 512 + tb);
                c0[ks] = vtr(lds + L_XW + 4096 + ks * 1024 + tb); c1[ks] = vtr(lds + L_XW + 4096 + ks * 1024 + 512 + tb);
            }
            __builtin_amdgcn_sched_barrier(0);
#pragma unroll
            for (int ks = 0; ks < 4; ++ks) {
                const bf16x8 a = {a0[ks][0], a0[ks][1], a0[ks][2], a0[ks][3], a1[ks][0], a1[ks][1], a1[ks][2], a1[ks][3]};
                const bf16x8 bb = {b0[ks][0], b0[ks][1], b0[ks][2], b0[ks][3], b1[ks][0], b1[ks][1], b1[ks][2], b1[ks][3]};
                const bf16x8 cc = {c0[ks][0], c0[ks][1], c0[ks][2], c0[ks][3], c1[ks][0], c1[ks][1], c1[ks][2], c1[ks][3]};
                hacc0 = __builtin_amdgcn_mfma_f32_32x32x16_bf16(a, bb, hacc0, 0, 0, 0);
                hacc1 = __builtin_amdgcn_mfma_f32_32x32x16_bf16(a, cc, hacc1, 0, 0, 0);
            }
#pragma unroll
            for (int q4 = 0; q4 < 4; ++q4) {
                const int n0 = 32 * wid + 8 * q4 + 4 * hi;
                u32x2 w0, w1; w0.x = cvtpk(hacc0[4 * q4 + 0], hacc0[4 * q4 + 1]); w0.y = cvtpk(hacc0[4 * q4 + 2], hacc0[4 * q4 + 3]);
                w1.x = cvtpk(hacc1[4 * q4 + 0], hacc1[4 * q4 + 1]); w1.y = cvtpk(hacc1[4 * q4 + 2], hacc1[4 * q4 + 3]);
                *(SC_LAS u32x2*)(lds + L_H + r32 * 256 + (((n0 >> 3) ^ (r32 & 15)) << 4) + (n0 & 7) * 2) = w0;
                *(SC_LAS u32x2*)(lds + L_H + (32 + r32) * 256 + (((n0 >> 3) ^ (r32 & 15)) << 4) + (n0 & 7) * 2) = w1;
            }
        }
        SC_BAR();
        {
            const SC_LAS float* yr = (const SC_LAS float*)(lds + L_Y) + orow * 68 + ocg * 8;
            const f32x4 y0 = *(const SC_LAS f32x4*)yr, y1 = *(const SC_LAS f32x4*)(yr + 4);
            float yv[8];
#pragma unroll
            for (int i = 0; i < 4; ++i) {
                const float ya = (i < 2) ? y0[2 * i] : y1[2 * i - 4], yb = (i < 2) ? y0[2 * i + 1] : y1[2 * i - 3];
                yv[2 * i] = (ya + dsk * lo16(xcur[i])) * lo16(zcur[i]); yv[2 * i + 1] = (yb + dsk * hi16(xcur[i])) * hi16(zcur[i]);
            }
            float ss = 0.f;
#pragma unroll
            for (int i = 0; i < 8; ++i) ss += yv[i] * yv[i];
            ss = xl_sum8(ss);
            if (ocg == 0) P.ssqp[(rowb + t0 + orow) * 32 + h] = ss;
            u32x4 w; w.x = cvtpk(yv[0], yv[1]); w.y = cvtpk(yv[2], yv[3]); w.z = cvtpk(yv[4], yv[5]); w.w = cvtpk(yv[6], yv[7]);
            if (!P.dry) *(u32x4*)(P.zp + (rowb + t0 + orow) * 2048 + h * 64 + ocg * 8) = w;
        }
    }
    __syncthreads();
#undef SC_LOAD
}
}
namespace mk {
#define GAS __attribute__((address_space(1)))
#define LAS __attribute__((address_space(3)))
typedef unsigned short bf16;
typedef unsigned v4u __attribute__((ext_vector_type(4)));
typedef float f32x4 __attribute__((ext_vector_type(4)));
typedef GAS unsigned gu32;
#define RLX_AGENT __ATOMIC_RELAXED, __HIP_MEMORY_SCOPE_AGENT
constexpr int NWAVES = 8;
constexpr int M = 16384, D = 1024, SEQ = 2048, NB = 8;
constexpr int SSD_NP = 5376, SSD_IN = 5152, SSD_DI = 2048, SSD_LD = 5120;
constexpr int AT_IN = 3072, DFF = 2816;
constexpr size_t MiB = 1u << 20;
constexpr size_t WS_CTL = 0, CTL_ZERO_BYTES = 64 * 1024;
constexpr size_t WS_CONST = 64 * 1024;
constexpr size_t WS_SSQ = 1 * MiB;
constexpr size_t WS_ROPE = 2 * MiB;
constexpr size_t WS_DT = 3 * MiB;
constexpr size_t WS_SSQP = 5 * MiB;
constexpr size_t WS_CP = 1 * MiB + 512 * 1024;
constexpr size_t WS_W = 7 * MiB;
constexpr size_t W_SSD_IN = 0, W_SSD_IN_SZ = (size_t)SSD_NP * D * 2;
constexpr size_t W_SSD_OUT = W_SSD_IN + 2 * W_SSD_IN_SZ, W_SSD_OUT_SZ = (size_t)D * SSD_DI * 2;
constexpr size_t W_AT_IN = W_SSD_OUT + 2 * W_SSD_OUT_SZ, W_AT_IN_SZ = (size_t)AT_IN * D * 2;
constexpr size_t W_AT_OUT = W_AT_IN + 2 * W_AT_IN_SZ, W_AT_OUT_SZ = (size_t)D * D * 2;
constexpr size_t W_UP = W_AT_OUT + 2 * W_AT_OUT_SZ, W_UP_SZ = (size_t)2 * DFF * D * 2;
constexpr size_t W_DOWN = W_UP + 4 * W_UP_SZ, W_DOWN_SZ = (size_t)D * DFF * 2;
constexpr size_t W_TOTAL = W_DOWN + 4 * W_DOWN_SZ;
constexpr size_t WS_XB = ((WS_W + W_TOTAL + MiB - 1) / MiB) * MiB;
constexpr size_t XB_PAD_FRONT = 4 * D * 2, XB_BYTES = (size_t)(M + 260) * D * 2;
constexpr size_t WS_BIG = ((WS_XB + XB_BYTES + MiB - 1) / MiB) * MiB;
constexpr size_t BIG_BYTES = (size_t)M * SSD_LD * 2;
constexpr size_t WS_DBG = WS_BIG + BIG_BYTES;
constexpr size_t WS_END = WS_DBG + (size_t)M * D * 2;
static_assert(WS_END <= 352 * MiB, "workspace map exceeds the guaranteed 352 MiB");
constexpr int CW_BAR = 1024;
constexpr int RING_BYTES = 131072, EPI_OFF = RING_BYTES, EPI_BYTES = 26624, MISC_OFF = EPI_OFF + EPI_BYTES;
constexpr int LDS_BYTES = 158720;
static_assert(MISC_OFF + 1024 <= LDS_BYTES && attn::LDS_BYTES <= RING_BYTES && scan::LDS_BYTES <= RING_BYTES, "LDS map");

#define LDS_WAIT() asm volatile("s_waitcnt lgkmcnt(0)" ::: "memory")
__device__ __forceinline__ unsigned f2bf(float f) { unsigned u = __builtin_bit_cast(unsigned, f); return (u + 0x7fffu + ((u >> 16) & 1u)) >> 16; }
__device__ __forceinline__ unsigned pk2(float lo, float hi) { return f2bf(lo) | (f2bf(hi) << 16); }

#define XB_TMO      128
#define XB_XCNT(j)  (256  + 64 * (j))
#define XB_XSUB(j)  (1280 + 64 * (j))
#define XB_XGEN(j)  (2304 + 64 * (j))
#define XB_TOP      3328
#define XB_TOPGEN   3392
#define XCD_BAR_WORDS 3456
#define XB_SPIN_CAP (1u << 20)
__device__ __forceinline__ unsigned xb_ld(unsigned* p)              { return __hip_atomic_load(p, __ATOMIC_RELAXED, __HIP_MEMORY_SCOPE_AGENT); }
__device__ __forceinline__ unsigned xb_add(unsigned* p, unsigned v) { return __hip_atomic_fetch_add(p, v, __ATOMIC_RELAXED, __HIP_MEMORY_SCOPE_AGENT); }
__device__ __forceinline__ unsigned xb_xcc_id() { return (unsigned)__builtin_amdgcn_s_getreg((3 << 11) | 20) & 0xFu; }
#define XB_SPIN(cond, bar) do { unsigned _sp = 0; while (cond) { __builtin_amdgcn_s_sleep(1); \
    if ((++_sp & 255u) == 0u) { if (xb_ld(&(bar)[XB_TMO])) break; if (_sp > XB_SPIN_CAP) { atomicAdd(&(bar)[XB_TMO], 1u); break; } } } } while (0)
struct XcdBarrier { unsigned* bar; unsigned x; volatile LAS unsigned* st; };
__device__ __forceinline__ XcdBarrier xcd_barrier_post(unsigned* bar, volatile LAS unsigned* st, bool leader) {
    XcdBarrier b; b.bar = bar; b.x = xb_xcc_id(); b.st = st;
    if (leader) (void)xb_add(&bar[XB_XCNT(b.x)], 1u);
    return b;
}
__device__ __forceinline__ void xcd_barrier_complete(unsigned* bar, unsigned x, unsigned& nloc, unsigned& nx) {
    const unsigned G = gridDim.x * gridDim.y * gridDim.z;
    unsigned sum, cnt, mine, sp = 0u;
    for (;;) {
        sum = 0u; cnt = 0u; mine = 0u;
#pragma unroll
        for (unsigned j = 0; j < 16; ++j) { const unsigned c = xb_ld(&bar[XB_XCNT(j)]); sum += c; cnt += (c > 0u) ? 1u : 0u; mine = (j == x) ? c : mine; }
        if (sum == G) break;
        __builtin_amdgcn_s_sleep(1);
        if ((++sp & 255u) == 0u) { if (xb_ld(&bar[XB_TMO])) break; if (sp > XB_SPIN_CAP) { atomicAdd(&bar[XB_TMO], 1u); break; } }
    }
    nloc = mine > 0u ? mine : 1u; nx = cnt > 0u ? cnt : 1u;
}
__device__ __forceinline__ void xcd_barrier(const XcdBarrier& b, const int wave_s) {
    asm volatile("s_waitcnt vmcnt(0)" ::: "memory");
    __syncthreads();
    if (wave_s == 0 && HW_LANE() == 0) {
        unsigned* bar = b.bar; asm volatile("" : "+s"(bar));
        __builtin_amdgcn_s_waitcnt(0);
        unsigned nloc = b.st[0], nx = b.st[1];
        if (nloc == 0u) { xcd_barrier_complete(bar, b.x, nloc, nx); b.st[0] = nloc; b.st[1] = nx; }
        const unsigned old = xb_add(&bar[XB_XSUB(b.x)], 1u);
        const unsigned gen = old / nloc;
        if (old + 1u == (gen + 1u) * nloc) {
            __builtin_amdgcn_fence(__ATOMIC_RELEASE, "agent");
            asm volatile("s_waitcnt vmcnt(0)" ::: "memory");
            const unsigned og = xb_add(&bar[XB_TOP], 1u);
            const unsigned tg = og / nx;
            if (og + 1u == (tg + 1u) * nx) xb_add(&bar[XB_TOPGEN], 1u);
            else XB_SPIN(xb_ld(&bar[XB_TOPGEN]) == tg, bar);
            __builtin_amdgcn_fence(__ATOMIC_ACQUIRE, "agent");
            xb_add(&bar[XB_XGEN(b.x)], 1u);
            asm volatile("s_waitcnt vmcnt(0)" ::: "memory");
        } else {
            XB_SPIN(xb_ld(&bar[XB_XGEN(b.x)]) == gen, bar);
            __builtin_amdgcn_fence(__ATOMIC_ACQUIRE, "agent");
            asm volatile("s_waitcnt vmcnt(0)" ::: "memory");
        }
    }
    __syncthreads();
}

__device__ __forceinline__ unsigned long long ldarg(LAS unsigned long long* AP, int i) {
    asm volatile("" : "+s"(i));
    const unsigned long long v = AP[i];
    return ((unsigned long long)(unsigned)__builtin_amdgcn_readfirstlane((int)(v >> 32)) << 32) | (unsigned long long)(unsigned)__builtin_amdgcn_readfirstlane((int)v);
}
struct Args { const void* in[25]; float* out; unsigned char* ws; int ph_lo, ph_hi; int dbg, pad; };

__device__ __forceinline__ float wave_sum(float v) {
    return xl_sum64(v);
}
template <class RowMap>
__device__ __forceinline__ void transpose_item(const float* W, int K, int N, const float* gain, int gmask, float gscale, bf16* WT, const RowMap& rm, LAS float* scr, int item, int item2, int lane) {
    const int nblk = N / 32, rs = lane >> 3, c4 = lane & 7, c = lane & 7;
    f32x4 va[8], vb[8]; float ga[8], gb[8];
    const int kA = 64 * (item / nblk), nA = 32 * (item % nblk);
    const int it2 = item2 < 0 ? item : item2; const int kB = 64 * (it2 / nblk), nB = 32 * (it2 % nblk);
#pragma unroll
    for (int i = 0; i < 8; ++i) { const int kk = 8 * i + rs; va[i] = *(const f32x4*)(W + (size_t)(kA + kk) * N + nA + 4 * c4); ga[i] = gain ? gain[(kA + kk) & gmask] * gscale : 1.0f; }
    if (item2 >= 0) {
#pragma unroll
        for (int i = 0; i < 8; ++i) { const int kk = 8 * i + rs; vb[i] = *(const f32x4*)(W + (size_t)(kB + kk) * N + nB + 4 * c4); gb[i] = gain ? gain[(kB + kk) & gmask] * gscale : 1.0f; }
    }
#pragma unroll
    for (int h = 0; h < 2; ++h) {
        if (h == 1 && item2 < 0) break;
        const int k0 = h ? kB : kA, n0 = h ? nB : nA;
#pragma unroll
        for (int i = 0; i < 8; ++i) { const int kk = 8 * i + rs; LAS float* d = scr + kk * 33 + 4 * c4; const f32x4 v = h ? vb[i] : va[i]; const float g = h ? gb[i] : ga[i]; d[0] = v[0] * g; d[1] = v[1] * g; d[2] = v[2] * g; d[3] = v[3] * g; }
        LDS_WAIT(); asm volatile("" ::: "memory");
#pragma unroll
        for (int j = 0; j < 4; ++j) { const int n = (lane >> 3) + 8 * j; const LAS float* sp = scr + (8 * c) * 33 + n;
            v4u o; o.x = pk2(sp[0 * 33], sp[1 * 33]); o.y = pk2(sp[2 * 33], sp[3 * 33]); o.z = pk2(sp[4 * 33], sp[5 * 33]); o.w = pk2(sp[6 * 33], sp[7 * 33]);
            *(GAS v4u*)(WT + (size_t)rm(n0 + n) * K + k0 + 8 * c) = o; }
        LDS_WAIT(); asm volatile("" ::: "memory");
    }
}
struct RowId { __device__ __forceinline__ int operator()(int n) const { return n; } };
struct RowUp { __device__ __forceinline__ int operator()(int n) const { const int u = n >= DFF, ch = u ? n - DFF : n; return (ch >> 7) * 256 + u * 128 + (ch & 127); } };

__global__ void __launch_bounds__(NWAVES * 64, 2) mega_fwd(Args args) {
    extern __shared__ __attribute__((aligned(16))) unsigned char lds_raw[];
    LAS unsigned char* lds = (LAS unsigned char*)lds_raw;
    volatile LAS unsigned* MISC = (volatile LAS unsigned*)(lds + MISC_OFF);
    const int G = gridDim.x; const int bx = blockIdx.x; const int vcu = (G % 8 == 0) ? (bx % 8) * (G / 8) + bx / 8 : bx;
    gu32* ctl = (gu32*)(args.ws + WS_CTL);
    const int wave_s = __builtin_amdgcn_readfirstlane((int)threadIdx.x >> 6);
    if (wave_s == 0) MISC[HW_LANE()] = 0u;
    __syncthreads();
    XcdBarrier bar = xcd_barrier_post((unsigned*)ctl + CW_BAR, MISC + 8, wave_s == 0 && HW_LANE() == 0);
#define GRID_BAR() xcd_barrier(bar, wave_s)
    LAS unsigned long long* AP = (LAS unsigned long long*)(lds + MISC_OFF + 256);
    if (wave_s == 0 && HW_LANE() < 27) AP[HW_LANE()] = ((const unsigned long long*)&args)[HW_LANE()];
    __syncthreads();
#define ARGP(T, i) ((T)(GAS void*)ldarg(AP, i))
#define x_in   ARGP(const float*, 0)
#define pos    ARGP(const int*, 1)
#define nmg    ARGP(const float*, 2)
#define nfg    ARGP(const float*, 3)
#define s_inw  ARGP(const float*, 4)
#define s_cw   ARGP(const float*, 5)
#define s_cb   ARGP(const float*, 6)
#define s_dtb  ARGP(const float*, 7)
#define s_alog ARGP(const float*, 8)
#define s_d    ARGP(const float*, 9)
#define s_ng   ARGP(const float*, 10)
#define s_ow   ARGP(const float*, 11)
#define a_inw  ARGP(const float*, 12)
#define a_qg   ARGP(const float*, 13)
#define a_kg   ARGP(const float*, 14)
#define a_lq1  ARGP(const float*, 15)
#define a_lk1  ARGP(const float*, 16)
#define a_lq2  ARGP(const float*, 17)
#define a_lk2  ARGP(const float*, 18)
#define a_sg   ARGP(const float*, 19)
#define a_ow   ARGP(const float*, 20)
#define f_uw   ARGP(const float*, 21)
#define f_cw   ARGP(const float*, 22)
#define f_cb   ARGP(const float*, 23)
#define f_dw   ARGP(const float*, 24)
#define xout   ARGP(float*, 25)
#define ws     ARGP(unsigned char*, 26)
#define cst    ((float*)(ws + WS_CONST))
#define SSQ    ((float*)(ws + WS_SSQ))
#define ROPE   ((float*)(ws + WS_ROPE))
#define DT     ((float*)(ws + WS_DT))
#define SSQP   ((float*)(ws + WS_SSQP))
#define Wb     ((bf16*)(ws + WS_W))
#define XB     ((bf16*)(ws + WS_XB + XB_PAD_FRONT))
#define BIG    ((bf16*)(ws + WS_BIG))
#define XLO    ((bf16*)(ws + WS_DBG))
#define CPT    ((float*)(ws + WS_CP))
#define ZPL    ((bf16*)(ws + WS_BIG))
#define XBCPL  ((bf16*)(ws + WS_BIG + (size_t)M * SSD_DI * 2))
#define CONV_MATRIX(kind_, idx_, worker_, nworkers_) do { \
        int tid_ = wave_s * 64 + HW_LANE(); asm volatile("" : "+v"(tid_)); const int lane_ = tid_ & 63, wave_ = wave_s; \
        LAS float* scr_ = (LAS float*)(lds + wave_ * 16384); const int j_ = (idx_); \
        constexpr int I_SI = (D / 64) * (SSD_IN / 32), I_SO = (SSD_DI / 64) * (D / 32), I_AI = (D / 64) * (AT_IN / 32), I_AO = (D / 64) * (D / 32), I_UP = (D / 64) * (2 * DFF / 32), I_DN = (DFF / 64) * (D / 32); \
        if ((kind_) == 0) { for (int it = (worker_); it < I_SI; it += 2 * (nworkers_)) transpose_item(s_inw + (size_t)j_ * D * SSD_IN, D, SSD_IN, nmg + (2 * j_) * D, 1023, 1.0f, (bf16*)((char*)Wb + W_SSD_IN + j_ * W_SSD_IN_SZ), RowId(), scr_, it, (it + (nworkers_) < I_SI) ? it + (nworkers_) : -1, lane_); \
            v4u* p_ = (v4u*)((char*)Wb + W_SSD_IN + j_ * W_SSD_IN_SZ + (size_t)SSD_IN * D * 2); const int n16_ = (SSD_NP - SSD_IN) * D * 2 / 16; \
            unsigned z_ = 0u; asm volatile("" : "+v"(z_)); for (int i = (worker_) * 64 + lane_; i < n16_; i += (nworkers_) * 64) p_[i] = (v4u){z_, z_, z_, z_}; } \
        else if ((kind_) == 1) { for (int it = (worker_); it < I_SO; it += 2 * (nworkers_)) transpose_item(s_ow + (size_t)j_ * SSD_DI * D, SSD_DI, D, s_ng + j_ * SSD_DI, 2047, 1.0f, (bf16*)((char*)Wb + W_SSD_OUT + j_ * W_SSD_OUT_SZ), RowId(), scr_, it, (it + (nworkers_) < I_SO) ? it + (nworkers_) : -1, lane_); } \
        else if ((kind_) == 2) { for (int it = (worker_); it < I_AI; it += 2 * (nworkers_)) transpose_item(a_inw + (size_t)j_ * D * AT_IN, D, AT_IN, nmg + (2 * j_ + 1) * D, 1023, 1.0f, (bf16*)((char*)Wb + W_AT_IN + j_ * W_AT_IN_SZ), RowId(), scr_, it, (it + (nworkers_) < I_AI) ? it + (nworkers_) : -1, lane_); } \
        else if ((kind_) == 3) { const float li_ = 0.8f - 0.6f * expf(-0.3f * (float)(2 * j_ + 1)); \
            for (int it = (worker_); it < I_AO; it += 2 * (nworkers_)) transpose_item(a_ow + (size_t)j_ * D * D, D, D, a_sg + j_ * 128, 127, 1.0f - li_, (bf16*)((char*)Wb + W_AT_OUT + j_ * W_AT_OUT_SZ), RowId(), scr_, it, (it + (nworkers_) < I_AO) ? it + (nworkers_) : -1, lane_); } \
        else if ((kind_) == 4) { for (int it = (worker_); it < I_UP; it += 2 * (nworkers_)) transpose_item(f_uw + (size_t)j_ * D * 2 * DFF, D, 2 * DFF, nfg + j_ * D, 1023, 1.0f, (bf16*)((char*)Wb + W_UP + j_ * W_UP_SZ), RowUp(), scr_, it, (it + (nworkers_) < I_UP) ? it + (nworkers_) : -1, lane_); } \
        else { for (int it = (worker_); it < I_DN; it += 2 * (nworkers_)) transpose_item(f_dw + (size_t)j_ * DFF * D, DFF, D, nullptr, 0, 1.0f, (bf16*)((char*)Wb + W_DOWN + j_ * W_DOWN_SZ), RowId(), scr_, it, (it + (nworkers_) < I_DN) ? it + (nworkers_) : -1, lane_); } \
    } while (0)
#define RUN_FILL(fid_, nwg_, part_) do { const int idle0_ = (nwg_) % G; if (bx >= idle0_ && idle0_ > 0) { \
        const int wk_ = (bx - idle0_) * NWAVES + wave_s, nwk_ = (G - idle0_) * NWAVES; \
          \
        unsigned long long code_ = (part_) == 0 ? ((fid_) == 0 ? 0xff1040ull : (fid_) == 1 ? 0xff51ull : (fid_) == 2 ? 0xff11ull : (fid_) == 3 ? 0xff42ull : 0xff53ull) \
                                                : ((fid_) == 0 ? 0xff302050ull : (fid_) == 1 ? 0xff41ull : (fid_) == 2 ? 0xff01ull : (fid_) == 3 ? 0xff312152ull : 0xff43ull); \
        for (;;) { const int e_ = (int)(code_ & 0xffu); if (e_ == 0xff) break; code_ >>= 8; CONV_MATRIX(e_ >> 4, e_ & 15, wk_, nwk_); } } } while (0)
    const int lo = args.ph_lo, hi = args.ph_hi;
    int phase = 0;
#define IN_PHASE() (phase >= lo && phase < hi)
#define END_PHASE(ty) do { if (IN_PHASE() && phase + 1 < hi) GRID_BAR(); ++phase; } while (0)
#ifndef PROBE_EPI_MODE
#define PROBE_EPI_MODE 0
#endif
#ifdef PROBE_DUP
#define REP_BEGIN(ty) _Pragma("unroll") for (int rep_ = ((ty) == PROBE_DUP ? 0 : 1); rep_ < 2; ++rep_) { const int dry = (rep_ == 0);
#define REP_END() if (dry) GRID_BAR(); }
#else
#define REP_BEGIN(ty) { const int dry = 0;
#define REP_END() }
#endif

    if (IN_PHASE()) { REP_BEGIN(0)
        int tid = wave_s * 64 + HW_LANE(); asm volatile("" : "+v"(tid));
        const int lane = tid & 63, wave = wave_s;
        LAS float* scr = (LAS float*)(lds + wave * 16384);
        const int gw = vcu * NWAVES + wave, NGW = G * NWAVES;
        CONV_MATRIX(0, 0, gw, NGW);
        { unsigned z_ = 0u; asm volatile("" : "+v"(z_));
          v4u* p = (v4u*)(ws + WS_XB); for (int i = vcu * 512 + tid; i < (int)(XB_PAD_FRONT / 16); i += G * 512) p[i] = (v4u){z_, z_, z_, z_};
          v4u* q = (v4u*)((char*)XB + (size_t)M * D * 2); for (int i = vcu * 512 + tid; i < 256 * D * 2 / 16; i += G * 512) q[i] = (v4u){z_, z_, z_, z_}; }
        for (int m = gw; m < M; m += NGW) {
            const f32x4* xr = (const f32x4*)(x_in + (size_t)m * D) + lane; float s = 0.f;
            unsigned long long* o8 = (unsigned long long*)(XB + (size_t)m * D) + lane;
#pragma unroll
            for (int j = 0; j < 4; ++j) { const f32x4 v = xr[64 * j]; s += (v[0] * v[0] + v[1] * v[1]) + (v[2] * v[2] + v[3] * v[3]); o8[64 * j] = (unsigned long long)pk2(v[0], v[1]) | ((unsigned long long)pk2(v[2], v[3]) << 32); }
            s = wave_sum(s);
            if (lane < 4) SSQ[(size_t)m * 4 + lane] = (lane == 0) ? s : 0.f;
            if (lane >= 16 && lane < 32) { const int i = lane & 7; const float invf = powf(500000.0f, -(float)(2 * i) / 16.0f); const float ang = (float)pos[m] * invf; ROPE[(size_t)m * 16 + (lane - 16)] = (lane < 24) ? cosf(ang) : sinf(ang); }
        }
        for (int i = vcu * 512 + tid; i < 2 * SSD_NP; i += G * 512) {
            const int j = i / SSD_NP, c = i % SSD_NP; float pb = 0.f, p0 = 0.f, p1 = 0.f, p2 = 0.f, p3 = 0.f;
            if (c < 2048) p3 = 1.f;
            else if (c < 5120) { const int ch = c - 2048; const float* w = s_cw + (size_t)j * 4 * 3072; pb = s_cb[(size_t)j * 3072 + ch]; p0 = w[ch]; p1 = w[3072 + ch]; p2 = w[2 * 3072 + ch]; p3 = w[3 * 3072 + ch]; }
            else if (c < 5152) { pb = s_dtb[j * 32 + (c - 5120)]; p3 = 1.f; }
            float* t = CPT + (size_t)j * 5 * SSD_NP; t[c] = pb; t[SSD_NP + c] = p0; t[2 * SSD_NP + c] = p1; t[3 * SSD_NP + c] = p2; t[4 * SSD_NP + c] = p3;
        }
        if (bx == 0 && wave == 0) {
            for (int j = 0; j < 2; ++j) {
                float mq = fabsf(a_qg[j * 64 + lane]), mkk = fabsf(a_kg[j * 64 + lane]);
                float d1 = a_lq1[j * 64 + lane] * a_lk1[j * 64 + lane], d2 = a_lq2[j * 64 + lane] * a_lk2[j * 64 + lane];
                mq = xl_max64(mq); mkk = xl_max64(mkk); d1 = xl_sum64(d1); d2 = xl_sum64(d2);
                const float li = 0.8f - 0.6f * expf(-0.3f * (float)(2 * j + 1));
                if (lane == 0) { cst[j] = mq * mkk * 64.0f * 0.125f * 1.4426950408889634f * 1.002f + 0.01f; cst[2 + j] = expf(d1) - expf(d2) + li; }
            }
        }
    REP_END() }
    END_PHASE(0);

    for (int layer = 0; layer < 4; ++layer) {
        const int j = layer >> 1;
        if ((layer & 1) == 0) {
            if (IN_PHASE()) { REP_BEGIN(1)
#ifdef PROBE_PLAIN_SSDIN
                if (dry) {
                    pg8::Gemm g0{XB, (const bf16*)((const char*)Wb + W_SSD_IN + j * W_SSD_IN_SZ), D, D, 256, 0};
                    pg8::StaticOrder S0; S0.init(64, 20, G, bx);
                    epi::EpiSsdIn E0{BIG, DT, s_dtb + j * 32, SSQ};
                    pg8::gemm_phase(lds, lds + EPI_OFF, g0, S0, E0, wave_s);
                } else
#endif
                {
                pg8::Gemm g{XB, (const bf16*)((const char*)Wb + W_SSD_IN + j * W_SSD_IN_SZ), D, D, 253, -3};
                pg8::StaticOrder S; S.init(65, SSD_NP / 256, G, bx);
                epi::EpiSsdConv E{ZPL, XBCPL, DT, SSQ, CPT + (size_t)j * 5 * SSD_NP};
                RUN_FILL(layer == 0 ? 0 : 3, 65 * (SSD_NP / 256), 0); __syncthreads();
                pg8::gemm_phase(lds, lds + EPI_OFF, g, S, E, wave_s);
                RUN_FILL(layer == 0 ? 0 : 3, 65 * (SSD_NP / 256), 1);
                }
            REP_END() }
            END_PHASE(1);
            if (IN_PHASE()) { REP_BEGIN(2)
                scan::Params sp{XBCPL, ZPL, DT, s_alog + j * 32, s_d + j * 32, SSQP, dry};
                for (int u = vcu; u < NB * 32; u += G) scan::unit(sp, u >> 5, u & 31, (LAS char*)lds, wave_s);
            REP_END() }
            END_PHASE(2);
            if (IN_PHASE()) { REP_BEGIN(4)
                pg8::Gemm g{ZPL, (const bf16*)((const char*)Wb + W_SSD_OUT + j * W_SSD_OUT_SZ), SSD_DI, SSD_DI, 256, 0};
                pg8::StaticOrder S; S.init(M / 256, D / 256, G, bx);
                if (layer == 0) { epi::EpiResidualG<1> E{x_in, XB, XLO, SSQ, SSQP, dry}; pg8::gemm_phase(lds, lds + EPI_OFF, g, S, E, wave_s); }
                else { epi::EpiResidualG<0> E{nullptr, XB, XLO, SSQ, SSQP, dry}; pg8::gemm_phase(lds, lds + EPI_OFF, g, S, E, wave_s); }
            REP_END() }
            END_PHASE(4);
        } else {
            if (IN_PHASE()) { REP_BEGIN(5)
                pg8::Gemm g{XB, (const bf16*)((const char*)Wb + W_AT_IN + j * W_AT_IN_SZ), D, D, 256, 0};
                pg8::StaticOrder S; S.init(M / 256, AT_IN / 256, G, bx);
                epi::EpiQKV E{BIG, SSQ, a_qg + j * 64, a_kg + j * 64, ROPE};
                pg8::gemm_phase(lds, lds + EPI_OFF, g, S, E, wave_s);
            REP_END() }
            END_PHASE(5);
            if (IN_PHASE()) { REP_BEGIN(6)
                attn::Params ap{BIG, cst[j], cst[2 + j], dry};
                for (int pi = vcu; pi < 512; pi += G) {
                    const int bh = pi >> 3, s = pi & 7;
                    attn::unit(ap, bh >> 3, bh & 7, s, (LAS char*)lds, wave_s);
                    attn::unit(ap, bh >> 3, bh & 7, 15 - s, (LAS char*)lds, wave_s);
                }
            REP_END() }
            END_PHASE(6);
            if (IN_PHASE()) { REP_BEGIN(7)
                pg8::Gemm g{BIG, (const bf16*)((const char*)Wb + W_AT_OUT + j * W_AT_OUT_SZ), AT_IN, D, 256, 0};
                pg8::StaticOrder S; S.init(M / 256, D / 256, G, bx);
                epi::EpiResidual<0> E{nullptr, nullptr, XB, XLO, SSQ, dry};
                pg8::gemm_phase(lds, lds + EPI_OFF, g, S, E, wave_s);
            REP_END() }
            END_PHASE(7);
        }
        if (IN_PHASE()) { REP_BEGIN(8)
            pg8::Gemm g{XB, (const bf16*)((const char*)Wb + W_UP + layer * W_UP_SZ), D, D, 254, -2};
            pg8::StaticOrder S; S.init(65, 2 * DFF / 256, G, bx);
            epi::EpiConvGate E{BIG, SSQ, f_cw + (size_t)layer * 3 * 2 * DFF, f_cb + (size_t)layer * 2 * DFF, dry * PROBE_EPI_MODE};
            if (layer < 3) { RUN_FILL(layer == 0 ? 1 : (layer == 1 ? 2 : 4), 65 * (2 * DFF / 256), 0); __syncthreads(); }
            pg8::gemm_phase(lds, lds + EPI_OFF, g, S, E, wave_s);
            if (layer < 3) RUN_FILL(layer == 0 ? 1 : (layer == 1 ? 2 : 4), 65 * (2 * DFF / 256), 1);
        REP_END() }
        END_PHASE(8);
        if (IN_PHASE()) { REP_BEGIN(9)
            pg8::Gemm g{BIG, (const bf16*)((const char*)Wb + W_DOWN + layer * W_DOWN_SZ), DFF, DFF, 256, 0};
            pg8::StaticOrder S; S.init(M / 256, D / 256, G, bx);
            if (layer == 3) { epi::EpiResidual<2> E{nullptr, xout, XB, XLO, SSQ, dry}; pg8::gemm_phase(lds, lds + EPI_OFF, g, S, E, wave_s); }
            else { epi::EpiResidual<0> E{nullptr, nullptr, XB, XLO, SSQ, dry}; pg8::gemm_phase(lds, lds + EPI_OFF, g, S, E, wave_s); }
        REP_END() }
        END_PHASE(9);
    }
#ifdef PROBE_EXTRA_BARS
    for (int i_ = 0; i_ < PROBE_EXTRA_BARS; ++i_) GRID_BAR();
#endif
}
#undef CONV_MATRIX
#undef RUN_FILL
#undef x_in
#undef pos
#undef nmg
#undef nfg
#undef s_inw
#undef s_cw
#undef s_cb
#undef s_dtb
#undef s_alog
#undef s_d
#undef s_ng
#undef s_ow
#undef a_inw
#undef a_qg
#undef a_kg
#undef a_lq1
#undef a_lk1
#undef a_lq2
#undef a_lk2
#undef a_sg
#undef a_ow
#undef f_uw
#undef f_cw
#undef f_cb
#undef f_dw
#undef xout
#undef ws
#undef cst
#undef SSQ
#undef ROPE
#undef DT
#undef SSQP
#undef Wb
#undef XB
#undef BIG
#undef XLO
#undef CPT
#undef ZPL
#undef XBCPL
#undef ARGP
constexpr int N_PHASES = 1 + 2 * 5 + 2 * 5;

static int g_grid = 0;
static void launch(void* const* d_in, float* d_out, void* d_ws, int ph_lo, int ph_hi, hipStream_t stream) {
    if (g_grid == 0) {
        int dev = 0, cus = 0;
        if (hipGetDevice(&dev) != hipSuccess || hipDeviceGetAttribute(&cus, hipDeviceAttributeMultiprocessorCount, dev) != hipSuccess) { fprintf(stderr, "device query failed\n"); g_grid = -1; return; }
        if (hipFuncSetAttribute((const void*)mega_fwd, hipFuncAttributeMaxDynamicSharedMemorySize, LDS_BYTES) != hipSuccess) { fprintf(stderr, "hipFuncSetAttribute failed\n"); g_grid = -1; return; }
        int per_cu = 0;
        (void)hipOccupancyMaxActiveBlocksPerMultiprocessor(&per_cu, (const void*)mega_fwd, NWAVES * 64, LDS_BYTES);
        (void)hipGetLastError();
        g_grid = cus;
        fprintf(stderr, "mega_fwd: %d CUs, occupancy query %d per CU\n", cus, per_cu);
    }
    if (g_grid < 0) return;
    (void)hipMemsetAsync((char*)d_ws + WS_CTL, 0, CTL_ZERO_BYTES, stream);
    Args a{};
    for (int i = 0; i < 25; ++i) a.in[i] = d_in[i];
    a.out = d_out; a.ws = (unsigned char*)d_ws; a.ph_lo = ph_lo; a.ph_hi = ph_hi;
    void* params[] = {&a};
    hipError_t e = hipLaunchCooperativeKernel((const void*)mega_fwd, dim3(g_grid), dim3(NWAVES * 64), params, LDS_BYTES, stream);
    if (e != hipSuccess) fprintf(stderr, "cooperative launch failed: %s (grid %d)\n", hipGetErrorString(e), g_grid);
}
}
extern "C" void kernel_launch(void* const* d_in, const int* in_sizes, int n_in, void* d_out, int out_size, void* d_ws, size_t ws_size, hipStream_t stream) {
    (void)in_sizes; (void)n_in; (void)out_size; (void)ws_size;
    mk::launch(d_in, (float*)d_out, d_ws, 0, mk::N_PHASES, stream);
}
```

Before: 2.628 ms.

## Store residual stream in fp16, drop lo-residual, prefetch epilogue params via async LDS loads

Switches the bf16 residual copy plus bf16 low-part correction to a single fp16 copy, and makes the GEMMs that consume it (SSD-in, QKV, FFN-up) use fp16 MFMA with fp16-transposed weights. This removes the extra low-part reads and adds in the residual epilogue. The conv epilogues now prefetch conv parameters and sum-of-squares rows straight into LDS with global_load_lds before the tile's MMA finishes, instead of loading them synchronously in the epilogue. It also adds probe-only template modes for attention and the epilogue. fp16 has a narrower range than bf16, which risks overflow or lower accuracy in the residual.

```diff
diff --git a/kernel.hip b/kernel.hip
--- a/kernel.hip
+++ b/kernel.hip
@@ -21,6 +21,9 @@
     v += __builtin_bit_cast(float, __builtin_amdgcn_update_dpp(0, __builtin_bit_cast(int, v), 0x143, 0xC, 0xF, false));
     return v;
 }
+#ifndef RES_F16
+#define RES_F16 1
+#endif
 #ifndef PG8_SP2
 #define PG8_SP2 1
 #endif
@@ -37,6 +40,11 @@
 __host__ __device__ __forceinline__ void stage_rc(int b, int& R, int& C) { const int st = b / 1024, sb = b % 1024, swz = sb ^ (((sb >> 9) & 1) << 5); R = (st >> 1) * 16 + swz / 64; C = (st & 1) * 32 + (swz % 64) / 2; }
 __host__ __device__ __forceinline__ int perm32(int rho) { const int n = rho >> 4, i = rho & 15; return 8 * (i >> 2) + 4 * n + (i & 3); }
 
+typedef _Float16 f16x8 __attribute__((ext_vector_type(8)));
+template <bool F16> __device__ __forceinline__ f32x4 mma16(bf16x8 a, bf16x8 b, f32x4 c) {
+    if constexpr (F16) return __builtin_amdgcn_mfma_f32_16x16x32_f16(__builtin_bit_cast(f16x8, a), __builtin_bit_cast(f16x8, b), c, 0, 0, 0);
+    else return __builtin_amdgcn_mfma_f32_16x16x32_bf16(a, b, c, 0, 0, 0);
+}
 struct Unit { int pm, pn; };
 struct Gemm { const bf16_t* A; const bf16_t* Bt; int lda, K, a_stride, a_off; };
 
@@ -76,7 +84,7 @@
 #define PG8_LDA(dst, b, h) do { _Pragma("unroll") for (int m = 0; m < 4; ++m) _Pragma("unroll") for (int k = 0; k < 2; ++k) dst[m][k] = *(const PG8_LAS bf16x8*)(lds + PG8_SA(b, h) + aoff + m * 2048 + k * 1024); } while (0)
 #define PG8_LDB(dst, b, h) do { _Pragma("unroll") for (int n = 0; n < 2; ++n) _Pragma("unroll") for (int k = 0; k < 2; ++k) dst[n][k] = *(const PG8_LAS bf16x8*)(lds + PG8_SB(b, h) + boff + n * 2048 + k * 1024); } while (0)
 #define PG8_MMA(ai, bj, At, Bt) do { __builtin_amdgcn_s_setprio(1); _Pragma("unroll") for (int m = 0; m < 4; ++m) _Pragma("unroll") for (int n = 0; n < 2; ++n) _Pragma("unroll") for (int k = 0; k < 2; ++k) \
-        acc[ai][bj][m][n] = __builtin_amdgcn_mfma_f32_16x16x32_bf16(Bt[n][k], At[m][k], acc[ai][bj][m][n], 0, 0, 0); __builtin_amdgcn_s_setprio(0); } while (0)
+        acc[ai][bj][m][n] = mma16<Epi::AF16>(Bt[n][k], At[m][k], acc[ai][bj][m][n]); __builtin_amdgcn_s_setprio(0); } while (0)
 #define PG8_WAIT_V(n) asm volatile("s_waitcnt vmcnt(" #n ")" ::: "memory")
 #define PG8_WAIT_L(n) asm volatile("s_waitcnt lgkmcnt(" #n ")" ::: "memory")
 #define PG8_BAR __builtin_amdgcn_s_barrier()
@@ -84,6 +92,7 @@
     Unit cur, nxt; int ui = 0;
     if (!S.next(0, cur)) return;
     if constexpr (Epi::KGROUP) E.unit_begin(cur, elds, wave_s);
+    if constexpr (Epi::PREFETCH) E.prefetch(cur, elds, wave_s);
     float zf = 0.f; if constexpr (!Epi::KGROUP) asm volatile("" : "+v"(zf));
     f32x4 acc[2][2][4][2];
 #pragma unroll
@@ -146,9 +155,11 @@
             PG8_WAIT_V(6); PG8_BAR; PG8_MMA(1, 1, At, B1); PG8_BAR;
 #endif
         }
-        if (wr == 0) PG8_BAR;
+        if (wr == 0) { if constexpr (Epi::PREFETCH) PG8_WAIT_V(8);
+            PG8_BAR; }
         E(acc, cur, wr, wc, elds);
         if (!has_next) break;
+        if constexpr (Epi::PREFETCH) E.prefetch(nxt, elds, wave_s);
 #pragma unroll
         for (int a = 0; a < 2; ++a)
 #pragma unroll
@@ -216,10 +227,14 @@
 __device__ __forceinline__ float silu_fast(float v) { return v * __builtin_amdgcn_rcpf(1.0f + __builtin_amdgcn_exp2f(-1.4426950408889634f * v)); }
 
 #ifndef RES_LO
-#define RES_LO 1
+#define RES_LO (RES_F16 ? 0 : 1)
 #endif
+typedef _Float16 h2_t __attribute__((ext_vector_type(2)));
+__device__ __forceinline__ unsigned pk_f16(float lo, float hi) { const h2_t v = {(_Float16)lo, (_Float16)hi}; return __builtin_bit_cast(unsigned, v); }
+__device__ __forceinline__ float f16_lo(unsigned w) { const h2_t v = __builtin_bit_cast(h2_t, w); const _Float16 a = v[0]; return (float)a; }
+__device__ __forceinline__ float f16_hi(unsigned w) { const h2_t v = __builtin_bit_cast(h2_t, w); const _Float16 a = v[1]; return (float)a; }
 template <int MODE  > struct EpiResidual {
-    static constexpr bool PERM = true, ROWIL = false, KGROUP = false;
+    static constexpr bool PERM = true, ROWIL = false, KGROUP = false, PREFETCH = false, AF16 = false;
     const float* xin_f32; float* xout_f32; bf16_t* xh; bf16_t* xl; float* ssq; int dry;
     __device__ __forceinline__ void operator()(f32x4 (&acc)[2][2][4][2], const Unit& u, int wr, int wc, EPI_LAS unsigned char* elds) const {
         int fr, fq; { int t_ = HW_LANE(); asm volatile("" : "+v"(t_)); fr = t_ & 15; fq = (t_ >> 4) & 3; }
@@ -248,6 +263,7 @@
                     else {
 #pragma unroll
                         for (int i = 0; i < 2; ++i) {
+                            if (RES_F16) { v0[2 * i] = f16_lo(xa[m][bj][i]); v0[2 * i + 1] = f16_hi(xa[m][bj][i]); v1[2 * i] = f16_lo(xa[m][bj][2 + i]); v1[2 * i + 1] = f16_hi(xa[m][bj][2 + i]); continue; }
                             v0[2 * i] = __builtin_bit_cast(float, xa[m][bj][i] << 16) + __builtin_bit_cast(float, xb_[m][bj][i] << 16);
                             v0[2 * i + 1] = __builtin_bit_cast(float, xa[m][bj][i] & 0xffff0000u) + __builtin_bit_cast(float, xb_[m][bj][i] & 0xffff0000u);
                             v1[2 * i] = __builtin_bit_cast(float, xa[m][bj][2 + i] << 16) + __builtin_bit_cast(float, xb_[m][bj][2 + i] << 16);
@@ -259,6 +275,7 @@
                     if (MODE == 2) { if (!dry) { *(f32x4*)(xout_f32 + o) = v0; *(f32x4*)(xout_f32 + o + 4) = v1; } }
                     else {
                         u32x4 h; h.x = cvt_pk_bf16(v0[0], v0[1]); h.y = cvt_pk_bf16(v0[2], v0[3]); h.z = cvt_pk_bf16(v1[0], v1[1]); h.w = cvt_pk_bf16(v1[2], v1[3]);
+                        if (RES_F16) { h.x = pk_f16(v0[0], v0[1]); h.y = pk_f16(v0[2], v0[3]); h.z = pk_f16(v1[0], v1[1]); h.w = pk_f16(v1[2], v1[3]); }
                         u32x4 l;
                         l.x = cvt_pk_bf16(v0[0] - __builtin_bit_cast(float, h.x << 16), v0[1] - __builtin_bit_cast(float, h.x & 0xffff0000u));
                         l.y = cvt_pk_bf16(v0[2] - __builtin_bit_cast(float, h.y << 16), v0[3] - __builtin_bit_cast(float, h.y & 0xffff0000u));
@@ -279,7 +296,7 @@
 };
 
 template <int MODE> struct EpiResidualG {
-    static constexpr bool PERM = true, ROWIL = false, KGROUP = true;
+    static constexpr bool PERM = true, ROWIL = false, KGROUP = true, PREFETCH = false, AF16 = false;
     const float* xin_f32; bf16_t* xh; bf16_t* xl; float* ssq; const float* ssqp; int dry;
     __device__ __forceinline__ void unit_begin(const Unit& u, EPI_LAS unsigned char* elds, int wave_s) const {
         int t = wave_s * 64 + HW_LANE(); asm volatile("" : "+v"(t));
@@ -311,7 +328,7 @@
 };
 
 struct EpiSsdIn {
-    static constexpr bool PERM = true, ROWIL = false, KGROUP = false;
+    static constexpr bool PERM = true, ROWIL = false, KGROUP = false, PREFETCH = false, AF16 = (RES_F16 != 0);
     bf16_t* proj; float* dt; const float* dtbias; const float* ssq;
     __device__ __forceinline__ void operator()(f32x4 (&acc)[2][2][4][2], const Unit& u, int wr, int wc, EPI_LAS unsigned char*) const {
         int fr, fq; { int t_ = HW_LANE(); asm volatile("" : "+v"(t_)); fr = t_ & 15; fq = (t_ >> 4) & 3; }
@@ -345,7 +362,7 @@
 };
 
 struct EpiQKV {
-    static constexpr bool PERM = true, ROWIL = false, KGROUP = false;
+    static constexpr bool PERM = true, ROWIL = false, KGROUP = false, PREFETCH = false, AF16 = (RES_F16 != 0);
     bf16_t* proj; const float* ssq; const float* qg; const float* kg; const float* rope;
     __device__ __forceinline__ void operator()(f32x4 (&acc)[2][2][4][2], const Unit& u, int wr, int wc, EPI_LAS unsigned char* elds) const {
         int fr, fq; { int t_ = HW_LANE(); asm volatile("" : "+v"(t_)); fr = t_ & 15; fq = (t_ >> 4) & 3; }
@@ -430,7 +447,7 @@
 };
 
 struct EpiSsdConv {
-    static constexpr bool PERM = true, ROWIL = true, KGROUP = false;
+    static constexpr bool PERM = true, ROWIL = true, KGROUP = false, PREFETCH = true, AF16 = (RES_F16 != 0);
     bf16_t* zp; bf16_t* xbc; float* dt; const float* ssq; const float* cp;
     template <bool MASK>
     __device__ __forceinline__ void conv_body(f32x4 (&acc)[2][2][4][2], const Unit& u, int wr, int wc, int fr, int fq, const EPI_LAS f32x4* hb, int R0) const {
@@ -475,21 +492,32 @@
             }
         }
     }
+    __device__ __forceinline__ void prefetch(const Unit& u, EPI_LAS unsigned char* elds, int wave_s) const {
+        if (wave_s < 5) {
+            int l_ = HW_LANE(); asm volatile("" : "+v"(l_)); const int t_id = wave_s * 64 + l_;
+            __builtin_amdgcn_global_load_lds((const unsigned*)(cp + (size_t)wave_s * 5376 + u.pn * 256 + l_ * 4), (EPI_LAS unsigned*)(elds + 12288 + wave_s * 1024), 16, 0, 0);
+            if (wave_s < 4) {
+                int row = u.pm * 253 - 3 + t_id; row = row < 0 ? 0 : (row >= MROWS ? MROWS - 1 : row);
+                __builtin_amdgcn_global_load_lds((const unsigned*)(ssq + (size_t)row * 4), (EPI_LAS unsigned*)(elds + 17408 + wave_s * 1024), 16, 0, 0);
+            }
+        }
+    }
     __device__ __forceinline__ void operator()(f32x4 (&acc)[2][2][4][2], const Unit& u, int wr, int wc, EPI_LAS unsigned char* elds) const {
         int fr, fq; { int t_ = HW_LANE(); asm volatile("" : "+v"(t_)); fr = t_ & 15; fq = (t_ >> 4) & 3; }
         const int R0 = u.pm * 253 - 3;
         EPI_LAS f32x4* hb = (EPI_LAS f32x4*)elds;
-        const int t_id = (wr * 4 + wc) * 64 + fq * 16 + fr;
-        f32x4 pld = {0.f, 0.f, 0.f, 0.f};
-        if (t_id < 320) pld = *(const f32x4*)(cp + (size_t)(t_id >> 6) * 5376 + u.pn * 256 + (t_id & 63) * 4);
-        { float rsv[2][4]; rstd8<1>(ssq, R0 + wr * 64 + 4 * fr, true, rsv);
+        { float rsv[2][4];
+          const EPI_LAS f32x4* SS = (const EPI_LAS f32x4*)(elds + 17408) + wr * 64 + 4 * fr;
 #pragma unroll
           for (int ai = 0; ai < 2; ++ai)
 #pragma unroll
+            for (int m = 0; m < 4; ++m) { const f32x4 a = SS[ai * 128 + m]; rsv[ai][m] = 1.0f / sqrtf(((a[0] + a[1]) + (a[2] + a[3])) * (1.0f / DMODEL) + EPS); }
+#pragma unroll
+          for (int ai = 0; ai < 2; ++ai)
+#pragma unroll
             for (int m = 0; m < 4; ++m)
 #pragma unroll
                 for (int bj = 0; bj < 2; ++bj) { acc[ai][bj][m][0] *= rsv[ai][m]; acc[ai][bj][m][1] *= rsv[ai][m]; } }
-        if (t_id < 320) *(EPI_LAS f32x4*)((EPI_LAS unsigned char*)hb + 12288 + t_id * 16) = pld;
         if (u.pn == 20) {
             if (wc == 0) {
 #pragma unroll
@@ -501,7 +529,7 @@
 #pragma unroll
                             for (int n = 0; n < 2; ++n) {
                                 const int c = 8 * fq + 4 * n;
-                                const f32x4 b = *(const f32x4*)(cp + 20 * 256 + c);
+                                const f32x4 b = *(const EPI_LAS f32x4*)(elds + 12288 + c * 4);
                                 f32x4 v = acc[ai][0][m][n] + b, o;
 #pragma unroll
                                 for (int e = 0; e < 4; ++e) o[e] = fmaxf(v[e], 0.f) + log1pf(expf(-fabsf(v[e])));
@@ -510,6 +538,7 @@
                         }
                     }
             }
+            asm volatile("s_waitcnt lgkmcnt(0)" ::: "memory"); __builtin_amdgcn_s_barrier(); asm volatile("" ::: "memory");
             return;
         }
         if (fr == 15) {
@@ -529,7 +558,7 @@
 };
 
 struct EpiConvGate {
-    static constexpr bool PERM = true, ROWIL = true, KGROUP = false;
+    static constexpr bool PERM = true, ROWIL = true, KGROUP = false, PREFETCH = true, AF16 = (RES_F16 != 0);
     bf16_t* H; const float* ssq; const float* cw; const float* cb; int dry;
     template <bool MASK>
     __device__ __forceinline__ void body(f32x4 (&acc)[2][2][4][2], const Unit& u, int wr, int wc, int fr, int fq, const EPI_LAS f32x4* hb, int R0) const {
@@ -573,21 +602,36 @@
             }
         }
     }
+    __device__ __forceinline__ void prefetch(const Unit& u, EPI_LAS unsigned char* elds, int wave_s) const {
+        if (wave_s < 4) {
+            int l_ = HW_LANE(); asm volatile("" : "+v"(l_)); const int t_id = wave_s * 64 + l_;
+            const int k = t_id >> 5, c = u.pn * 128 + (t_id & 31) * 4;
+            __builtin_amdgcn_global_load_lds((const unsigned*)((k < 2 ? cb + k * 2816 : cw + (size_t)(k - 2) * 2816) + c), (EPI_LAS unsigned*)(elds + 8192 + wave_s * 1024), 16, 0, 0);
+            int row = u.pm * 254 - 2 + t_id; row = row < 0 ? 0 : (row >= MROWS ? MROWS - 1 : row);
+            __builtin_amdgcn_global_load_lds((const unsigned*)(ssq + (size_t)row * 4), (EPI_LAS unsigned*)(elds + 12288 + wave_s * 1024), 16, 0, 0);
+        }
+    }
     __device__ __forceinline__ void operator()(f32x4 (&acc)[2][2][4][2], const Unit& u, int wr, int wc, EPI_LAS unsigned char* elds) const {
+#ifdef PROBE_EPI_MODE
+        if (dry == 3) { asm volatile("" :: "v"(acc[0][0][0][0][0]), "v"(acc[1][1][3][1][3])); return; }
+#endif
         int fr, fq; { int t_ = HW_LANE(); asm volatile("" : "+v"(t_)); fr = t_ & 15; fq = (t_ >> 4) & 3; }
         const int R0 = u.pm * 254 - 2;
         EPI_LAS f32x4* hb = (EPI_LAS f32x4*)elds;
         const int t_id = (wr * 4 + wc) * 64 + fq * 16 + fr;
-        f32x4 pld = {0.f, 0.f, 0.f, 0.f};
-        if (t_id < 256) { const int k = t_id >> 5, c = u.pn * 128 + (t_id & 31) * 4; pld = *(const f32x4*)((k < 2 ? cb + k * 2816 : cw + (size_t)(k - 2) * 2816) + c); }
-        { float rsv[2][4]; rstd8<1>(ssq, R0 + wr * 64 + 4 * fr, true, rsv);
+        (void)t_id;
+        { float rsv[2][4];
+          const EPI_LAS f32x4* SS = (const EPI_LAS f32x4*)(elds + 12288) + wr * 64 + 4 * fr;
 #pragma unroll
           for (int ai = 0; ai < 2; ++ai)
 #pragma unroll
+            for (int m = 0; m < 4; ++m) { const f32x4 a = SS[ai * 128 + m]; rsv[ai][m] = 1.0f / sqrtf(((a[0] + a[1]) + (a[2] + a[3])) * (1.0f / DMODEL) + EPS); }
+#pragma unroll
+          for (int ai = 0; ai < 2; ++ai)
+#pragma unroll
             for (int m = 0; m < 4; ++m)
 #pragma unroll
                 for (int bj = 0; bj < 2; ++bj) { acc[ai][bj][m][0] *= rsv[ai][m]; acc[ai][bj][m][1] *= rsv[ai][m]; } }
-        if (t_id < 256) *(EPI_LAS f32x4*)((EPI_LAS unsigned char*)hb + 8192 + t_id * 16) = pld;
         if (fr == 15) {
 #pragma unroll
             for (int ai = 0; ai < 2; ++ai)
@@ -599,7 +643,7 @@
         }
         asm volatile("s_waitcnt lgkmcnt(0)" ::: "memory"); __builtin_amdgcn_s_barrier(); asm volatile("" ::: "memory");
         const int tf = (u.pm * 254) & 2047;
-        if (dry < 2) { if (tf <= 1 || tf + 253 >= 2048) body<true>(acc, u, wr, wc, fr, fq, hb, R0); else body<false>(acc, u, wr, wc, fr, fq, hb, R0); }
+        if (dry < 2 || dry > 4) { if (tf <= 1 || tf + 253 >= 2048) body<true>(acc, u, wr, wc, fr, fq, hb, R0); else body<false>(acc, u, wr, wc, fr, fq, hb, R0); }
         asm volatile("s_waitcnt lgkmcnt(0)" ::: "memory"); __builtin_amdgcn_s_barrier(); asm volatile("" ::: "memory");
     }
 };
@@ -621,6 +665,7 @@
 
 struct Params { bf16_t* qkv; float mb; float lam; int dry; };
 
+template <int MODE = 0>
 __device__ __forceinline__ void unit(const Params& P, int b, int h, int blk, AT_LAS char* lds, const int wave_s) {
     int tid = wave_s * 64 + HW_LANE(); asm volatile("" : "+v"(tid));
     const int lane = tid & 63, r32 = lane & 31, hi = lane >> 5;
@@ -663,7 +708,7 @@
     const int vbase = KT_BYTES + ((lane >> 4) & 1) * 32 + (lane & 3) * 8 + (4 * hi + ((lane & 15) >> 2)) * 64;
     for (int t = 0; t < nt; ++t) {
         const int s = t & 1;
-        if (t + 1 < nt) AT_LOAD(t + 1);
+        if (MODE != 4) { if (t + 1 < nt) AT_LOAD(t + 1); }
         if (t < my_nt) {
             const AT_LAS char* st = lds + s * STG;
             bf16x8 kf[8];
@@ -678,24 +723,25 @@
             AT_VLOAD(0, 0);
             __builtin_amdgcn_sched_barrier(0);
             f32x16 p0 = negm, p1 = negm;
+            if (MODE != 3) {
 #pragma unroll
             for (int d0 = 0; d0 < 4; ++d0) {
                 p0 = __builtin_amdgcn_mfma_f32_32x32x16_bf16(kf[2 * d0], qr[d0], p0, 0, 0, 0);
                 p1 = __builtin_amdgcn_mfma_f32_32x32x16_bf16(kf[2 * d0 + 1], qr[d0], p1, 0, 0, 0);
-            }
+            } }
             __builtin_amdgcn_sched_barrier(0);
             AT_VLOAD(1, 1);
             __builtin_amdgcn_sched_barrier(0);
             float sacc0 = 0.f, sacc1 = 0.f;
 #pragma unroll
-            for (int r = 0; r < 16; ++r) { p0[r] = __builtin_amdgcn_exp2f(p0[r]); p1[r] = __builtin_amdgcn_exp2f(p1[r]); sacc0 += p0[r]; sacc1 += p1[r]; }
+            for (int r = 0; r < 16; ++r) { if (MODE != 1) { p0[r] = __builtin_amdgcn_exp2f(p0[r]); p1[r] = __builtin_amdgcn_exp2f(p1[r]); } sacc0 += p0[r]; sacc1 += p1[r]; }
             lsum += sacc0 + sacc1;
             u32x4 pw[4];
 #pragma unroll
             for (int j = 0; j < 4; ++j) { pw[0][j] = cvtpk(p0[2 * j], p0[2 * j + 1]); pw[1][j] = cvtpk(p0[8 + 2 * j], p0[8 + 2 * j + 1]); pw[2][j] = cvtpk(p1[2 * j], p1[2 * j + 1]); pw[3][j] = cvtpk(p1[8 + 2 * j], p1[8 + 2 * j + 1]); }
 #define AT_PV(bk, buf) do { _Pragma("unroll") for (int ks = 0; ks < 4; ++ks) { \
                 const bf16x8 vf = {vlo[buf][ks][0], vlo[buf][ks][1], vlo[buf][ks][2], vlo[buf][ks][3], vhi[buf][ks][0], vhi[buf][ks][1], vhi[buf][ks][2], vhi[buf][ks][3]}; \
-                o[bk] = __builtin_amdgcn_mfma_f32_32x32x16_bf16(__builtin_bit_cast(bf16x8, pw[ks]), vf, o[bk], 0, 0, 0); } } while (0)
+                if (MODE != 2) o[bk] = __builtin_amdgcn_mfma_f32_32x32x16_bf16(__builtin_bit_cast(bf16x8, pw[ks]), vf, o[bk], 0, 0, 0); else asm volatile("" :: "v"(pw[ks])); } } while (0)
             __builtin_amdgcn_sched_barrier(0);
             AT_PV(0, 0); __builtin_amdgcn_sched_barrier(0); AT_VLOAD(2, 0); __builtin_amdgcn_sched_barrier(0);
             AT_PV(1, 1); __builtin_amdgcn_sched_barrier(0); AT_VLOAD(3, 1); __builtin_amdgcn_sched_barrier(0);
@@ -704,8 +750,8 @@
 #undef AT_VLOAD
 #undef AT_PV
         }
-        if (t + 1 < nt) AT_STORE(s ^ 1);
-        __syncthreads();
+        if (MODE != 4) { if (t + 1 < nt) AT_STORE(s ^ 1); }
+        if (MODE != 5) __syncthreads();
     }
     lsum = xl_swap32_sum(lsum);
     AT_LAS float* wsf = (AT_LAS float*)(lds + L_WSF) + wid * 64;
@@ -991,6 +1037,7 @@
 #define LDS_WAIT() asm volatile("s_waitcnt lgkmcnt(0)" ::: "memory")
 __device__ __forceinline__ unsigned f2bf(float f) { unsigned u = __builtin_bit_cast(unsigned, f); return (u + 0x7fffu + ((u >> 16) & 1u)) >> 16; }
 __device__ __forceinline__ unsigned pk2(float lo, float hi) { return f2bf(lo) | (f2bf(hi) << 16); }
+template <bool F16> __device__ __forceinline__ unsigned pk2x(float lo, float hi) { if constexpr (F16) return epi::pk_f16(lo, hi); else return pk2(lo, hi); }
 
 #define XB_TMO      128
 #define XB_XCNT(j)  (256  + 64 * (j))
@@ -1063,7 +1110,7 @@
 __device__ __forceinline__ float wave_sum(float v) {
     return xl_sum64(v);
 }
-template <class RowMap>
+template <bool F16  , class RowMap>
 __device__ __forceinline__ void transpose_item(const float* W, int K, int N, const float* gain, int gmask, float gscale, bf16* WT, const RowMap& rm, LAS float* scr, int item, int item2, int lane) {
     const int nblk = N / 32, rs = lane >> 3, c4 = lane & 7, c = lane & 7;
     f32x4 va[8], vb[8]; float ga[8], gb[8];
@@ -1084,7 +1131,7 @@
         LDS_WAIT(); asm volatile("" ::: "memory");
 #pragma unroll
         for (int j = 0; j < 4; ++j) { const int n = (lane >> 3) + 8 * j; const LAS float* sp = scr + (8 * c) * 33 + n;
-            v4u o; o.x = pk2(sp[0 * 33], sp[1 * 33]); o.y = pk2(sp[2 * 33], sp[3 * 33]); o.z = pk2(sp[4 * 33], sp[5 * 33]); o.w = pk2(sp[6 * 33], sp[7 * 33]);
+            v4u o; o.x = pk2x<F16>(sp[0 * 33], sp[1 * 33]); o.y = pk2x<F16>(sp[2 * 33], sp[3 * 33]); o.z = pk2x<F16>(sp[4 * 33], sp[5 * 33]); o.w = pk2x<F16>(sp[6 * 33], sp[7 * 33]);
             *(GAS v4u*)(WT + (size_t)rm(n0 + n) * K + k0 + 8 * c) = o; }
         LDS_WAIT(); asm volatile("" ::: "memory");
     }
@@ -1150,15 +1197,15 @@
         int tid_ = wave_s * 64 + HW_LANE(); asm volatile("" : "+v"(tid_)); const int lane_ = tid_ & 63, wave_ = wave_s; \
         LAS float* scr_ = (LAS float*)(lds + wave_ * 16384); const int j_ = (idx_); \
         constexpr int I_SI = (D / 64) * (SSD_IN / 32), I_SO = (SSD_DI / 64) * (D / 32), I_AI = (D / 64) * (AT_IN / 32), I_AO = (D / 64) * (D / 32), I_UP = (D / 64) * (2 * DFF / 32), I_DN = (DFF / 64) * (D / 32); \
-        if ((kind_) == 0) { for (int it = (worker_); it < I_SI; it += 2 * (nworkers_)) transpose_item(s_inw + (size_t)j_ * D * SSD_IN, D, SSD_IN, nmg + (2 * j_) * D, 1023, 1.0f, (bf16*)((char*)Wb + W_SSD_IN + j_ * W_SSD_IN_SZ), RowId(), scr_, it, (it + (nworkers_) < I_SI) ? it + (nworkers_) : -1, lane_); \
+        if ((kind_) == 0) { for (int it = (worker_); it < I_SI; it += 2 * (nworkers_)) transpose_item<(RES_F16 != 0)>(s_inw + (size_t)j_ * D * SSD_IN, D, SSD_IN, nmg + (2 * j_) * D, 1023, 1.0f, (bf16*)((char*)Wb + W_SSD_IN + j_ * W_SSD_IN_SZ), RowId(), scr_, it, (it + (nworkers_) < I_SI) ? it + (nworkers_) : -1, lane_); \
             v4u* p_ = (v4u*)((char*)Wb + W_SSD_IN + j_ * W_SSD_IN_SZ + (size_t)SSD_IN * D * 2); const int n16_ = (SSD_NP - SSD_IN) * D * 2 / 16; \
             unsigned z_ = 0u; asm volatile("" : "+v"(z_)); for (int i = (worker_) * 64 + lane_; i < n16_; i += (nworkers_) * 64) p_[i] = (v4u){z_, z_, z_, z_}; } \
-        else if ((kind_) == 1) { for (int it = (worker_); it < I_SO; it += 2 * (nworkers_)) transpose_item(s_ow + (size_t)j_ * SSD_DI * D, SSD_DI, D, s_ng + j_ * SSD_DI, 2047, 1.0f, (bf16*)((char*)Wb + W_SSD_OUT + j_ * W_SSD_OUT_SZ), RowId(), scr_, it, (it + (nworkers_) < I_SO) ? it + (nworkers_) : -1, lane_); } \
-        else if ((kind_) == 2) { for (int it = (worker_); it < I_AI; it += 2 * (nworkers_)) transpose_item(a_inw + (size_t)j_ * D * AT_IN, D, AT_IN, nmg + (2 * j_ + 1) * D, 1023, 1.0f, (bf16*)((char*)Wb + W_AT_IN + j_ * W_AT_IN_SZ), RowId(), scr_, it, (it + (nworkers_) < I_AI) ? it + (nworkers_) : -1, lane_); } \
+        else if ((kind_) == 1) { for (int it = (worker_); it < I_SO; it += 2 * (nworkers_)) transpose_item<false>(s_ow + (size_t)j_ * SSD_DI * D, SSD_DI, D, s_ng + j_ * SSD_DI, 2047, 1.0f, (bf16*)((char*)Wb + W_SSD_OUT + j_ * W_SSD_OUT_SZ), RowId(), scr_, it, (it + (nworkers_) < I_SO) ? it + (nworkers_) : -1, lane_); } \
+        else if ((kind_) == 2) { for (int it = (worker_); it < I_AI; it += 2 * (nworkers_)) transpose_item<(RES_F16 != 0)>(a_inw + (size_t)j_ * D * AT_IN, D, AT_IN, nmg + (2 * j_ + 1) * D, 1023, 1.0f, (bf16*)((char*)Wb + W_AT_IN + j_ * W_AT_IN_SZ), RowId(), scr_, it, (it + (nworkers_) < I_AI) ? it + (nworkers_) : -1, lane_); } \
         else if ((kind_) == 3) { const float li_ = 0.8f - 0.6f * expf(-0.3f * (float)(2 * j_ + 1)); \
-            for (int it = (worker_); it < I_AO; it += 2 * (nworkers_)) transpose_item(a_ow + (size_t)j_ * D * D, D, D, a_sg + j_ * 128, 127, 1.0f - li_, (bf16*)((char*)Wb + W_AT_OUT + j_ * W_AT_OUT_SZ), RowId(), scr_, it, (it + (nworkers_) < I_AO) ? it + (nworkers_) : -1, lane_); } \
-        else if ((kind_) == 4) { for (int it = (worker_); it < I_UP; it += 2 * (nworkers_)) transpose_item(f_uw + (size_t)j_ * D * 2 * DFF, D, 2 * DFF, nfg + j_ * D, 1023, 1.0f, (bf16*)((char*)Wb + W_UP + j_ * W_UP_SZ), RowUp(), scr_, it, (it + (nworkers_) < I_UP) ? it + (nworkers_) : -1, lane_); } \
-        else { for (int it = (worker_); it < I_DN; it += 2 * (nworkers_)) transpose_item(f_dw + (size_t)j_ * DFF * D, DFF, D, nullptr, 0, 1.0f, (bf16*)((char*)Wb + W_DOWN + j_ * W_DOWN_SZ), RowId(), scr_, it, (it + (nworkers_) < I_DN) ? it + (nworkers_) : -1, lane_); } \
+            for (int it = (worker_); it < I_AO; it += 2 * (nworkers_)) transpose_item<false>(a_ow + (size_t)j_ * D * D, D, D, a_sg + j_ * 128, 127, 1.0f - li_, (bf16*)((char*)Wb + W_AT_OUT + j_ * W_AT_OUT_SZ), RowId(), scr_, it, (it + (nworkers_) < I_AO) ? it + (nworkers_) : -1, lane_); } \
+        else if ((kind_) == 4) { for (int it = (worker_); it < I_UP; it += 2 * (nworkers_)) transpose_item<(RES_F16 != 0)>(f_uw + (size_t)j_ * D * 2 * DFF, D, 2 * DFF, nfg + j_ * D, 1023, 1.0f, (bf16*)((char*)Wb + W_UP + j_ * W_UP_SZ), RowUp(), scr_, it, (it + (nworkers_) < I_UP) ? it + (nworkers_) : -1, lane_); } \
+        else { for (int it = (worker_); it < I_DN; it += 2 * (nworkers_)) transpose_item<false>(f_dw + (size_t)j_ * DFF * D, DFF, D, nullptr, 0, 1.0f, (bf16*)((char*)Wb + W_DOWN + j_ * W_DOWN_SZ), RowId(), scr_, it, (it + (nworkers_) < I_DN) ? it + (nworkers_) : -1, lane_); } \
     } while (0)
 #define RUN_FILL(fid_, nwg_, part_) do { const int idle0_ = (nwg_) % G; if (bx >= idle0_ && idle0_ > 0) { \
         const int wk_ = (bx - idle0_) * NWAVES + wave_s, nwk_ = (G - idle0_) * NWAVES; \
@@ -1194,7 +1241,7 @@
             const f32x4* xr = (const f32x4*)(x_in + (size_t)m * D) + lane; float s = 0.f;
             unsigned long long* o8 = (unsigned long long*)(XB + (size_t)m * D) + lane;
 #pragma unroll
-            for (int j = 0; j < 4; ++j) { const f32x4 v = xr[64 * j]; s += (v[0] * v[0] + v[1] * v[1]) + (v[2] * v[2] + v[3] * v[3]); o8[64 * j] = (unsigned long long)pk2(v[0], v[1]) | ((unsigned long long)pk2(v[2], v[3]) << 32); }
+            for (int j = 0; j < 4; ++j) { const f32x4 v = xr[64 * j]; s += (v[0] * v[0] + v[1] * v[1]) + (v[2] * v[2] + v[3] * v[3]); o8[64 * j] = (unsigned long long)pk2x<(RES_F16 != 0)>(v[0], v[1]) | ((unsigned long long)pk2x<(RES_F16 != 0)>(v[2], v[3]) << 32); }
             s = wave_sum(s);
             if (lane < 4) SSQ[(size_t)m * 4 + lane] = (lane == 0) ? s : 0.f;
             if (lane >= 16 && lane < 32) { const int i = lane & 7; const float invf = powf(500000.0f, -(float)(2 * i) / 16.0f); const float ang = (float)pos[m] * invf; ROPE[(size_t)m * 16 + (lane - 16)] = (lane < 24) ? cosf(ang) : sinf(ang); }
@@ -1264,8 +1311,11 @@
                 attn::Params ap{BIG, cst[j], cst[2 + j], dry};
                 for (int pi = vcu; pi < 512; pi += G) {
                     const int bh = pi >> 3, s = pi & 7;
-                    attn::unit(ap, bh >> 3, bh & 7, s, (LAS char*)lds, wave_s);
-                    attn::unit(ap, bh >> 3, bh & 7, 15 - s, (LAS char*)lds, wave_s);
+#ifdef PROBE_ATT_MODE
+                    if (dry) { attn::unit<PROBE_ATT_MODE>(ap, bh >> 3, bh & 7, s, (LAS char*)lds, wave_s); attn::unit<PROBE_ATT_MODE>(ap, bh >> 3, bh & 7, 15 - s, (LAS char*)lds, wave_s); } else
+#endif
+                    { attn::unit(ap, bh >> 3, bh & 7, s, (LAS char*)lds, wave_s);
+                      attn::unit(ap, bh >> 3, bh & 7, 15 - s, (LAS char*)lds, wave_s); }
                 }
             REP_END() }
             END_PHASE(6);
```

After: 2.552 ms. 2.9% less time.
